# Kernel optimization log

Hardware: AMD Instinct MI355X
Metric: run time of the kernel (lower is better)

## Reference

```python
"""One inference step of a 4-layer hybrid streaming encoder trunk (chunk-causal, CHUNK = 64).

Layer i uses token mixer (i mod 3): 0 = differential attention, 1 = multi-scale retention,
2 = causal chunked spatial-gating MLP. Each layer is a single pre-RMSNorm sub-layer whose
mixer branch carries its own SiLU gate path (Mamba-block style widening); there is no
separate channel mixer.

Inputs:
  x_prompt      (BATCH, SEQ, D_MODEL)          first SEQ frames of BATCH new streams (positions 0..SEQ-1)
  x_sample      (DEC_BATCH, DEC_SEQ, D_MODEL)  next frames of DEC_BATCH running streams (positions PAST_LEN..)
  cache_k_attn  (N_A, DEC_BATCH, PAST_LEN, 2*A_HEADS, A_HD)  post-QK-norm, post-rotary keys of diff-attn layers
  cache_v_attn  (N_A, DEC_BATCH, PAST_LEN, A_HEADS, A_VD)    values of diff-attn layers
  state_ret     (N_B, DEC_BATCH, R_HEADS, R_DK, R_DV)        retention recurrent state
  followed by the weights (see setup_inputs).

Output tuple:
  (y_prompt      (BATCH, SEQ, D_MODEL),
   y_sample      (DEC_BATCH, DEC_SEQ, D_MODEL),
   new_k_attn_prompt (N_A, BATCH, SEQ, 2*A_HEADS, A_HD),
   new_v_attn_prompt (N_A, BATCH, SEQ, A_HEADS, A_VD),
   new_k_attn_sample (N_A, DEC_BATCH, DEC_SEQ, 2*A_HEADS, A_HD),
   new_v_attn_sample (N_A, DEC_BATCH, DEC_SEQ, A_HEADS, A_VD),
   new_state_ret_prompt (N_B, BATCH, R_HEADS, R_DK, R_DV),
   new_state_ret_sample (N_B, DEC_BATCH, R_HEADS, R_DK, R_DV),
   new_v_mix_sample (N_C, DEC_BATCH, DEC_SEQ, M_W))   normalised v rows opening a new 128-chunk
"""
import math
import jax, jax.numpy as jnp
from jax import lax

D_MODEL = 2048
BATCH = 1
SEQ = 16384
DEPTH = 4
DEC_BATCH = 8
DEC_SEQ = 64
PAST_LEN = 2048

CHUNK = 64
N_MIXERS = 3
ROPE_THETA = 10000.0
EPS = 1e-6

A_HD = 64
A_VD = 2 * A_HD
A_HEADS = D_MODEL // A_VD
A_W = A_HEADS * A_VD
Q_BLOCK = 128

R_DK = 256
R_HEADS = D_MODEL // R_DK
R_DV = 2 * R_DK
R_QK = R_HEADS * R_DK
R_V = R_HEADS * R_DV

M_CHUNK = 128
M_GROUPS = 8
M_W = 2 * D_MODEL
M_GD = M_W // M_GROUPS

N_A = (DEPTH + 2) // 3
N_B = (DEPTH + 1) // 3
N_C = DEPTH // 3


def rms_norm(x, w):
    xf = x.astype(jnp.float32)
    y = xf * lax.rsqrt(jnp.mean(xf * xf, axis=-1, keepdims=True) + EPS)
    return (y * w.astype(jnp.float32)).astype(x.dtype)


def rms_norm_plain(x):
    xf = x.astype(jnp.float32)
    return xf * lax.rsqrt(jnp.mean(xf * xf, axis=-1, keepdims=True) + EPS)


def split_heads(x, heads):
    return x.reshape(x.shape[:-1] + (heads, x.shape[-1] // heads))


def rope(x, pos):
    d = x.shape[-1]
    inv = ROPE_THETA ** (-jnp.arange(0, d, 2, dtype=jnp.float32) / d)
    ang = pos.astype(jnp.float32)[:, None] * inv[None, :]
    cos = jnp.cos(ang)[None, :, None, :]
    sin = jnp.sin(ang)[None, :, None, :]
    xf = x.astype(jnp.float32)
    x1, x2 = xf[..., : d // 2], xf[..., d // 2:]
    return jnp.concatenate([x1 * cos - x2 * sin, x2 * cos + x1 * sin], axis=-1).astype(x.dtype)


def diff_lambda(lq1, lk1, lq2, lk2, lam_init):
    f = lambda a: a.astype(jnp.float32)
    return jnp.exp(jnp.sum(f(lq1) * f(lk1))) - jnp.exp(jnp.sum(f(lq2) * f(lk2))) + lam_init


def diff_project(h, pos, w_in, q_gain, k_gain):
    z = h @ w_in
    q, k, v, g = jnp.split(z, 4, axis=-1)
    q = rope(rms_norm(split_heads(q, 2 * A_HEADS), q_gain), pos)
    k = rope(rms_norm(split_heads(k, 2 * A_HEADS), k_gain), pos)
    v = split_heads(v, A_HEADS)
    return q, k, v, g


def diff_attend(q, k, v, q_pos, k_pos, lam):
    b, t = q.shape[:2]
    s_len = k.shape[1]
    sc = jnp.einsum('bthd,bshd->bhts', q.astype(jnp.float32), k.astype(jnp.float32)) * (A_HD ** -0.5)
    visible = k_pos[None, :] < ((q_pos // CHUNK + 1) * CHUNK)[:, None]
    sc = jnp.where(visible[None, None], sc, -jnp.inf)
    p = jax.nn.softmax(sc, axis=-1).reshape(b, A_HEADS, 2, t, s_len)
    a = p[:, :, 0] - lam * p[:, :, 1]
    return jnp.einsum('bhts,bshe->bthe', a, v.astype(jnp.float32))


def diff_output(o, g, sub_gain, lam_init, w_out):
    o = rms_norm(o, sub_gain) * (1.0 - lam_init)
    o = o.reshape(o.shape[:2] + (A_W,)).astype(g.dtype) * jax.nn.silu(g)
    return o @ w_out


def diff_attn_prompt(h, pos, w_in, w_out, q_gain, k_gain, lam, lam_init, sub_gain):
    q, k, v, g = diff_project(h, pos, w_in, q_gain, k_gain)
    b, s = h.shape[:2]
    nb = s // Q_BLOCK
    qb = jnp.moveaxis(q.reshape(b, nb, Q_BLOCK, 2 * A_HEADS, A_HD), 1, 0)
    pb = pos.reshape(nb, Q_BLOCK)
    o = lax.map(lambda blk: diff_attend(blk[0], k, v, blk[1], pos, lam), (qb, pb))
    o = jnp.moveaxis(o, 0, 1).reshape(b, s, A_HEADS, A_VD)
    return diff_output(o, g, sub_gain, lam_init, w_out), k, v


def diff_attn_sample(h, pos, k_past, v_past, w_in, w_out, q_gain, k_gain, lam, lam_init, sub_gain):
    q, k, v, g = diff_project(h, pos, w_in, q_gain, k_gain)
    k_all = jnp.concatenate([k_past.astype(k.dtype), k], axis=1)
    v_all = jnp.concatenate([v_past.astype(v.dtype), v], axis=1)
    k_pos = jnp.arange(k_all.shape[1], dtype=jnp.int32)
    o = diff_attend(q, k_all, v_all, pos, k_pos, lam)
    return diff_output(o, g, sub_gain, lam_init, w_out), k, v


def ret_log_gamma():
    return jnp.log1p(-(2.0 ** (-5.0 - jnp.arange(R_HEADS, dtype=jnp.float32))))


def ret_project(h, pos, w_in):
    z = h @ w_in
    q, k, v, g = jnp.split(z, [R_QK, 2 * R_QK, 2 * R_QK + R_V], axis=-1)
    q = rope(split_heads(q, R_HEADS), pos)
    k = rope(split_heads(k, R_HEADS), pos) * (R_DK ** -0.5)
    v = split_heads(v, R_HEADS)
    return q, k, v, g


def retention_chunk(state, q, k, v):
    L = q.shape[1]
    lg = ret_log_gamma()
    idx = jnp.arange(L, dtype=jnp.float32)
    diff = idx[:, None] - idx[None, :]
    decay = jnp.where(diff >= 0, jnp.exp(lg[:, None, None] * jnp.maximum(diff, 0.0)), 0.0)
    qf, kf, vf = q.astype(jnp.float32), k.astype(jnp.float32), v.astype(jnp.float32)
    inner = jnp.einsum('bihd,bjhd->bhij', qf, kf) * decay[None]
    o = jnp.einsum('bhij,bjhe->bihe', inner, vf)
    cross_decay = jnp.exp(lg[None, :] * (idx[:, None] + 1.0))
    o = o + jnp.einsum('bihd,bhde->bihe', qf, state) * cross_decay[None, :, :, None]
    k_decay = jnp.exp(lg[:, None] * (L - 1.0 - idx[None, :]))
    new_state = state * jnp.exp(lg * L)[None, :, None, None] + jnp.einsum('bjhd,bjhe,hj->bhde', kf, vf, k_decay)
    return new_state, o


def ret_output(o, g, w_out):
    o = rms_norm_plain(o)
    o = o.reshape(o.shape[:2] + (R_V,)).astype(g.dtype) * jax.nn.silu(g)
    return o @ w_out


def retention_prompt(h, pos, w_in, w_out):
    q, k, v, g = ret_project(h, pos, w_in)
    b, s = h.shape[:2]
    nc = s // CHUNK
    to_chunks = lambda a: jnp.moveaxis(a.reshape((b, nc, CHUNK) + a.shape[2:]), 1, 0)
    s0 = jnp.zeros((b, R_HEADS, R_DK, R_DV), jnp.float32)
    s_fin, o = lax.scan(lambda st, xs: retention_chunk(st, xs[0], xs[1], xs[2]), s0,
                        (to_chunks(q), to_chunks(k), to_chunks(v)))
    o = jnp.moveaxis(o, 0, 1).reshape(b, s, R_HEADS, R_DV)
    return ret_output(o, g, w_out), s_fin


def retention_sample(h, pos, state, w_in, w_out):
    q, k, v, g = ret_project(h, pos, w_in)
    s_new, o = retention_chunk(state.astype(jnp.float32), q, k, v)
    return ret_output(o, g, w_out), s_new


def cmlp_branch(h, w_in, w_out, v_gain, w_s, b_s, chunk_len):
    z = h @ w_in
    u, v, g = jnp.split(z, 3, axis=-1)
    v = rms_norm(jax.nn.gelu(v), v_gain)
    b, s = h.shape[:2]
    nc = s // chunk_len
    vc = v.reshape(b, nc, chunk_len, M_GROUPS, M_GD)
    w = jnp.tril(w_s[:, :chunk_len, :chunk_len])
    mix = jnp.einsum('gij,bcjgd->bcigd', w, vc) + b_s[:, :chunk_len].T[None, None, :, :, None]
    y = jax.nn.gelu(u) * mix.reshape(b, s, M_W).astype(u.dtype) * jax.nn.silu(g)
    return y @ w_out, v


def setup_inputs(seed: int = 0) -> dict:
    key = jax.random.key(seed)
    ks = jax.random.split(key, 24)
    nrm = lambda k, shape, scale: jax.random.normal(k, shape, jnp.float32) * scale
    gain = lambda k, shape: 1.0 + 0.01 * jax.random.normal(k, shape, jnp.float32)
    return {
        "x_prompt": nrm(ks[0], (BATCH, SEQ, D_MODEL), 1.0),
        "x_sample": nrm(ks[1], (DEC_BATCH, DEC_SEQ, D_MODEL), 1.0),
        "cache_k_attn": nrm(ks[2], (N_A, DEC_BATCH, PAST_LEN, 2 * A_HEADS, A_HD), 1.0),
        "cache_v_attn": nrm(ks[3], (N_A, DEC_BATCH, PAST_LEN, A_HEADS, A_VD), 1.0),
        "state_ret": nrm(ks[4], (N_B, DEC_BATCH, R_HEADS, R_DK, R_DV), 0.1),
        "norm_w": gain(ks[5], (DEPTH, D_MODEL)),
        "a_w_in": nrm(ks[6], (N_A, D_MODEL, 4 * A_W), D_MODEL ** -0.5),
        "a_w_out": nrm(ks[7], (N_A, A_W, D_MODEL), A_W ** -0.5),
        "a_q_gain": gain(ks[8], (N_A, A_HD)),
        "a_k_gain": gain(ks[9], (N_A, A_HD)),
        "a_lam_q1": nrm(ks[10], (N_A, A_HD), 0.1),
        "a_lam_k1": nrm(ks[11], (N_A, A_HD), 0.1),
        "a_lam_q2": nrm(ks[12], (N_A, A_HD), 0.1),
        "a_lam_k2": nrm(ks[13], (N_A, A_HD), 0.1),
        "a_sub_gain": gain(ks[14], (N_A, A_VD)),
        "r_w_in": nrm(ks[15], (N_B, D_MODEL, 2 * R_QK + 2 * R_V), D_MODEL ** -0.5),
        "r_w_out": nrm(ks[16], (N_B, R_V, D_MODEL), R_V ** -0.5),
        "c_w_in": nrm(ks[17], (N_C, D_MODEL, 3 * M_W), D_MODEL ** -0.5),
        "c_w_out": nrm(ks[18], (N_C, M_W, D_MODEL), M_W ** -0.5),
        "c_v_gain": gain(ks[19], (N_C, M_W)),
        "c_w_s": nrm(ks[20], (N_C, M_GROUPS, M_CHUNK, M_CHUNK), M_CHUNK ** -0.5),
        "c_b_s": 1.0 + nrm(ks[21], (N_C, M_GROUPS, M_CHUNK), 0.1),
    }


def reference(x_prompt, x_sample, cache_k_attn, cache_v_attn, state_ret, norm_w,
              a_w_in, a_w_out, a_q_gain, a_k_gain, a_lam_q1, a_lam_k1, a_lam_q2, a_lam_k2, a_sub_gain,
              r_w_in, r_w_out, c_w_in, c_w_out, c_v_gain, c_w_s, c_b_s):
    hp, hs = x_prompt, x_sample
    s_len = x_prompt.shape[1]
    dec_len = x_sample.shape[1]
    past = cache_k_attn.shape[2]
    pos_p = jnp.arange(s_len, dtype=jnp.int32)
    pos_s = past + jnp.arange(dec_len, dtype=jnp.int32)

    kp_l, vp_l, ks_l, vs_l = [], [], [], []
    sp_l, ss_l, vm_l = [], [], []
    for i in range(DEPTH):
        kind = i % N_MIXERS
        j = i // N_MIXERS
        np_in = rms_norm(hp, norm_w[i])
        ns_in = rms_norm(hs, norm_w[i])
        if kind == 0:
            lam_init = 0.8 - 0.6 * math.exp(-0.3 * i)
            lam = diff_lambda(a_lam_q1[j], a_lam_k1[j], a_lam_q2[j], a_lam_k2[j], lam_init)
            yp, kp, vp = diff_attn_prompt(np_in, pos_p, a_w_in[j], a_w_out[j], a_q_gain[j], a_k_gain[j],
                                          lam, lam_init, a_sub_gain[j])
            ys, kn, vn = diff_attn_sample(ns_in, pos_s, cache_k_attn[j], cache_v_attn[j], a_w_in[j], a_w_out[j],
                                          a_q_gain[j], a_k_gain[j], lam, lam_init, a_sub_gain[j])
            kp_l.append(kp); vp_l.append(vp); ks_l.append(kn); vs_l.append(vn)
        elif kind == 1:
            yp, st_p = retention_prompt(np_in, pos_p, r_w_in[j], r_w_out[j])
            ys, st_s = retention_sample(ns_in, pos_s, state_ret[j], r_w_in[j], r_w_out[j])
            sp_l.append(st_p); ss_l.append(st_s)
        else:
            yp, _ = cmlp_branch(np_in, c_w_in[j], c_w_out[j], c_v_gain[j], c_w_s[j], c_b_s[j], M_CHUNK)
            ys, v_s = cmlp_branch(ns_in, c_w_in[j], c_w_out[j], c_v_gain[j], c_w_s[j], c_b_s[j], dec_len)
            vm_l.append(v_s)
        hp = hp + yp.astype(hp.dtype)
        hs = hs + ys.astype(hs.dtype)

    return (hp, hs, jnp.stack(kp_l), jnp.stack(vp_l), jnp.stack(ks_l), jnp.stack(vs_l),
            jnp.stack(sp_l), jnp.stack(ss_l), jnp.stack(vm_l))
```

## Files before the change

### kernel.hip

```cpp
#include <hip/hip_runtime.h>
#include <cstdio>
#include <cstdint>

namespace pg8 {
#define PG8_LAS __attribute__((address_space(3)))
typedef unsigned short bf16_t;
typedef short bf16x8 __attribute__((ext_vector_type(8)));
typedef float f32x4 __attribute__((ext_vector_type(4)));
typedef unsigned u32x4 __attribute__((ext_vector_type(4)));
constexpr int BM = 256, BK = 64, HALF = 128, HTB = HALF * BK * 2, STAGE_BYTES = 8 * HTB, NXCD = 8, WGM = 8;

__host__ __device__ __forceinline__ int lds_byte(int r, int c) { const int st = (r >> 4) * 2 + (c >> 5), rr = r & 15, cc = c & 31, ob = rr * 64 + cc * 2; return st * 1024 + (ob ^ (((ob >> 9) & 1) << 5)); }
__host__ __device__ __forceinline__ void stage_rc(int b, int& R, int& C) { const int st = b / 1024, sb = b % 1024, swz = sb ^ (((sb >> 9) & 1) << 5); R = (st >> 1) * 16 + swz / 64; C = (st & 1) * 32 + (swz % 64) / 2; }
__host__ __device__ __forceinline__ int perm32(int rho) { const int n = rho >> 4, i = rho & 15; return 8 * (i >> 2) + 4 * n + (i & 3); }

struct Unit { int pm, pn; const char* a; const char* b; };
struct GemmP { int lda, ldb, nt; };

struct StaticOrder {
    int nM, nN, nwg, G, c; const char* A; const char* B; size_t ta, tb;
    __host__ __device__ void init(int nM_, int nN_, int G_, int c_, const void* A_, const void* B_, int lda, int ldb) { nM = nM_; nN = nN_; nwg = nM * nN; G = G_; c = c_; A = (const char*)A_; B = (const char*)B_; ta = (size_t)BM * lda * 2; tb = (size_t)BM * ldb * 2; }
    __host__ __device__ bool next(int i, Unit& u) const {
        const long L = (long)i * G + c; if (L >= nwg) return false;
        int wgid = (int)L; { const int q = nwg / NXCD, r = nwg % NXCD, xcd = wgid % NXCD, off = wgid / NXCD; wgid = (xcd < r ? xcd * (q + 1) : r * (q + 1) + (xcd - r) * q) + off; }
        const int nig = WGM * nN, gid = wgid / nig, fm = gid * WGM, gsz = (nM - fm) < WGM ? (nM - fm) : WGM;
        u.pm = fm + ((wgid % nig) % gsz); u.pn = (wgid % nig) / gsz; u.a = A + (size_t)u.pm * ta; u.b = B + (size_t)u.pn * tb; return true;
    }
    __device__ __forceinline__ void a_ready(const Unit&) const {}
    __device__ __forceinline__ void done(const Unit&) const {}
};

__device__ __forceinline__ unsigned cvt_pk_bf16(float lo, float hi) { unsigned r; asm volatile("v_cvt_pk_bf16_f32 %0, %1, %2" : "=v"(r) : "v"(lo), "v"(hi)); return r; }

struct EpiStoreBf16 {
    static constexpr int BMODE = 1;
    bf16_t* O; int ldc;
    __device__ __forceinline__ void operator()(const f32x4 (&acc)[2][2][4][2], const Unit& u, int wr, int wc, int fr, int fq) const {
        const int row0 = u.pm * BM + wr * 64 + fr; const int col0 = u.pn * BM + wc * 32 + 8 * fq;
#pragma unroll
        for (int ai = 0; ai < 2; ++ai)
#pragma unroll
            for (int m = 0; m < 4; ++m) { bf16_t* rowp = O + (size_t)(row0 + ai * HALF + m * 16) * ldc + col0;
#pragma unroll
                for (int bj = 0; bj < 2; ++bj) { const f32x4 v0 = acc[ai][bj][m][0], v1 = acc[ai][bj][m][1];
                    u32x4 w; w.x = cvt_pk_bf16(v0[0], v0[1]); w.y = cvt_pk_bf16(v0[2], v0[3]); w.z = cvt_pk_bf16(v1[0], v1[1]); w.w = cvt_pk_bf16(v1[2], v1[3]);
                    *(u32x4*)(rowp + bj * HALF) = w; } }
    }
};
struct EpiResid {
    static constexpr int BMODE = 0;
    const float* base_p; const float* base_s; float* out; int split;
    __device__ __forceinline__ void operator()(const f32x4 (&acc)[2][2][4][2], const Unit& u, int wr, int wc, int fr, int fq) const {
        const int col0 = u.pn * BM + wc * 32 + 4 * fq;
#pragma unroll
        for (int ai = 0; ai < 2; ++ai)
#pragma unroll
            for (int m = 0; m < 4; ++m) { const int r = u.pm * BM + ai * HALF + wr * 64 + m * 16 + fr;
                const float* bp = (r < split) ? base_p + (size_t)r * 2048 : base_s + (size_t)(r - split) * 2048; float* op = out + (size_t)r * 2048;
#pragma unroll
                for (int bj = 0; bj < 2; ++bj)
#pragma unroll
                    for (int n = 0; n < 2; ++n) { const int c = col0 + bj * HALF + n * 16; const f32x4 bs = *(const f32x4*)(bp + c); *(f32x4*)(op + c) = bs + acc[ai][bj][m][n]; }
                if (m & 1) asm volatile("" ::: "memory"); }
    }
};

template <class Epi, class Sched, bool ALIGN_EPI = true>
__device__ __forceinline__ void gemm_phase(PG8_LAS unsigned char* lds, const GemmP g, const Sched& S, const Epi& E) {
    int tid = threadIdx.x; asm volatile("" : "+v"(tid));
    const int wid = __builtin_amdgcn_readfirstlane(tid >> 6), lane = tid & 63, wr = wid >> 2, wc = wid & 3, fr = lane & 15, fq = lane >> 4;
    const int nt = g.nt;
    unsigned voffA[2], voffB[2];
#pragma unroll
    for (int i = 0; i < 2; ++i) { int R, C; stage_rc(tid * 16 + i * 8192, R, C); const int Rb = Epi::BMODE == 2 ? (64 * (R >> 5) + perm32(R & 31)) : Epi::BMODE == 1 ? ((R & ~31) + perm32(R & 31)) : R;
        voffA[i] = (unsigned)(R * g.lda + C) * 2u; voffB[i] = (unsigned)(Rb * g.ldb + C) * 2u; }
    const size_t kstep = (size_t)(BK * 2);
    const size_t hstepA = (size_t)HALF * g.lda * 2, hstepB = (size_t)(Epi::BMODE == 2 ? 32 : HALF) * g.ldb * 2;
    const unsigned ldsw = (unsigned)wid * 1024u;
    const int aoff = lds_byte(wr * 64 + fr, fq * 8), boff = lds_byte(wc * 32 + fr, fq * 8);
#define PG8_SA(b, h) (((b) * 2 + (h)) * HTB)
#define PG8_SB(b, h) ((4 + (b) * 2 + (h)) * HTB)
#define PG8_STAGE(bufoff, gbase, voff) do { _Pragma("unroll") for (int _i = 0; _i < 2; ++_i) \
        __builtin_amdgcn_global_load_lds((const unsigned*)((const char*)(gbase) + (voff)[_i]), (PG8_LAS unsigned*)(lds + (bufoff) + ldsw + _i * 8192), 16, 0, 0); } while (0)
#define PG8_LDA(dst, b, h) do { _Pragma("unroll") for (int m = 0; m < 4; ++m) _Pragma("unroll") for (int k = 0; k < 2; ++k) dst[m][k] = *(const PG8_LAS bf16x8*)(lds + PG8_SA(b, h) + aoff + m * 2048 + k * 1024); } while (0)
#define PG8_LDB(dst, b, h) do { _Pragma("unroll") for (int n = 0; n < 2; ++n) _Pragma("unroll") for (int k = 0; k < 2; ++k) dst[n][k] = *(const PG8_LAS bf16x8*)(lds + PG8_SB(b, h) + boff + n * 2048 + k * 1024); } while (0)
#define PG8_MMA(ai, bj, At, Bt) do { __builtin_amdgcn_s_setprio(1); _Pragma("unroll") for (int m = 0; m < 4; ++m) _Pragma("unroll") for (int n = 0; n < 2; ++n) _Pragma("unroll") for (int k = 0; k < 2; ++k) \
        acc[ai][bj][m][n] = __builtin_amdgcn_mfma_f32_16x16x32_bf16(Bt[n][k], At[m][k], acc[ai][bj][m][n], 0, 0, 0); __builtin_amdgcn_s_setprio(0); } while (0)
#define PG8_WAIT_V(n) asm volatile("s_waitcnt vmcnt(" #n ")" ::: "memory")
#define PG8_WAIT_L(n) asm volatile("s_waitcnt lgkmcnt(" #n ")" ::: "memory")
#define PG8_BAR __builtin_amdgcn_s_barrier()
#define PG8_SCHED __builtin_amdgcn_sched_barrier(0)
    Unit cur, nxt; int ui = 0;
    if (!S.next(0, cur)) return;
    f32x4 acc[2][2][4][2];
#pragma unroll
    for (int a = 0; a < 2; ++a)
#pragma unroll
        for (int b = 0; b < 2; ++b)
#pragma unroll
            for (int m = 0; m < 4; ++m)
#pragma unroll
                for (int n = 0; n < 2; ++n) acc[a][b][m][n] = (f32x4){0.f, 0.f, 0.f, 0.f};
    bf16x8 At[4][2], B0[2][2], B1[2][2];
    const char* cA = cur.a; const char* cB = cur.b;
    S.a_ready(cur);
    PG8_STAGE(PG8_SB(0, 0), cB, voffB); PG8_STAGE(PG8_SB(0, 1), cB + hstepB, voffB); PG8_STAGE(PG8_SA(0, 0), cA, voffA); PG8_STAGE(PG8_SA(0, 1), cA + hstepA, voffA);
    if (wr == 1) PG8_BAR;
    PG8_WAIT_V(2); PG8_BAR;
    PG8_STAGE(PG8_SB(1, 0), cB + kstep, voffB); PG8_STAGE(PG8_SA(1, 0), cA + kstep, voffA); PG8_STAGE(PG8_SB(1, 1), cB + hstepB + kstep, voffB);
    PG8_WAIT_V(6); PG8_BAR;
    for (;;) {
        const bool has_next = S.next(ui + 1, nxt);
        const char* nA = has_next ? nxt.a : cA; const char* nB = has_next ? nxt.b : cB;
        for (int t = 0; t < nt; t += 2) {
            const bool last = (t == nt - 2);
            const char* a1 = cA + (size_t)(t + 1) * kstep;
            const char* a2 = last ? nA : cA + (size_t)(t + 2) * kstep; const char* b2 = last ? nB : cB + (size_t)(t + 2) * kstep;
            const char* a3 = a2 + kstep; const char* b3 = b2 + kstep;
            if (last && has_next) S.a_ready(nxt);
            PG8_LDB(B0, 0, 0); PG8_LDB(B1, 0, 1); PG8_SCHED; PG8_LDA(At, 0, 0); PG8_STAGE(PG8_SA(1, 1), a1 + hstepA, voffA);
            PG8_WAIT_V(8); PG8_WAIT_L(0); PG8_BAR; PG8_MMA(0, 0, At, B0); PG8_MMA(0, 1, At, B1); PG8_BAR; PG8_SCHED;
            PG8_LDA(At, 0, 1); PG8_STAGE(PG8_SB(0, 0), b2, voffB); PG8_STAGE(PG8_SB(0, 1), b2 + hstepB, voffB); PG8_STAGE(PG8_SA(0, 0), a2, voffA);
            PG8_WAIT_V(8); PG8_WAIT_L(0); PG8_BAR; PG8_MMA(1, 0, At, B0); PG8_MMA(1, 1, At, B1); PG8_BAR; PG8_SCHED;
            PG8_LDB(B0, 1, 0); PG8_LDB(B1, 1, 1); PG8_SCHED; PG8_LDA(At, 1, 0); PG8_STAGE(PG8_SA(0, 1), a2 + hstepA, voffA);
            PG8_WAIT_V(8); PG8_WAIT_L(0); PG8_BAR; PG8_MMA(0, 0, At, B0); PG8_MMA(0, 1, At, B1); PG8_BAR; PG8_SCHED;
            PG8_LDA(At, 1, 1); PG8_STAGE(PG8_SB(1, 0), b3, voffB); PG8_STAGE(PG8_SB(1, 1), b3 + hstepB, voffB); PG8_STAGE(PG8_SA(1, 0), a3, voffA);
            PG8_WAIT_V(8); PG8_WAIT_L(0); PG8_BAR; PG8_MMA(1, 0, At, B0); PG8_MMA(1, 1, At, B1); PG8_BAR; PG8_SCHED;
        }
        if constexpr (ALIGN_EPI) { if (wr == 0) PG8_BAR; }
        E(acc, cur, wr, wc, fr, fq); S.done(cur);
        if (!has_next) break;
#pragma unroll
        for (int a = 0; a < 2; ++a)
#pragma unroll
            for (int b = 0; b < 2; ++b)
#pragma unroll
                for (int m = 0; m < 4; ++m)
#pragma unroll
                    for (int n = 0; n < 2; ++n) acc[a][b][m][n] = (f32x4){0.f, 0.f, 0.f, 0.f};
        cur = nxt; cA = nA; cB = nB; ++ui;
        if constexpr (ALIGN_EPI) { if (wr == 1) PG8_BAR; }
    }
    PG8_WAIT_V(0);
    if constexpr (!ALIGN_EPI) { if (wr == 0) PG8_BAR; }
    PG8_BAR;
#undef PG8_SA
#undef PG8_SB
#undef PG8_STAGE
#undef PG8_LDA
#undef PG8_LDB
#undef PG8_MMA
#undef PG8_WAIT_V
#undef PG8_WAIT_L
#undef PG8_BAR
#undef PG8_SCHED
}
}

constexpr int NWAVES = 8, NTHR = 512;
constexpr int DM = 2048, MP = 16384, MS = 512, MT = MP + MS, PAST = 2048, DECL = 64, NB = 8;
constexpr int KCROWS = PAST + DECL;
constexpr float EPS = 1e-6f;
constexpr float LOG2E = 1.4426950408889634f;
constexpr float C2 = 0.125f * LOG2E;

enum { I_XP = 0, I_XS, I_CK, I_CV, I_SR, I_NW, I_AWIN, I_AWOUT, I_AQG, I_AKG, I_LQ1, I_LK1, I_LQ2, I_LK2, I_ASG, I_RWIN, I_RWOUT, I_CWIN, I_CWOUT, I_CVG, I_CWS, I_CBS, N_IN };
constexpr size_t O_YP = 0, O_YS = O_YP + (size_t)MP * DM, O_KP = O_YS + (size_t)MS * DM, O_VP = O_KP + 2 * (size_t)MP * DM, O_KS = O_VP + 2 * (size_t)MP * DM, O_VS = O_KS + 2 * (size_t)MS * DM,
                 O_SP = O_VS + 2 * (size_t)MS * DM, O_SS = O_SP + (size_t)8 * 256 * 512, O_VM = O_SS + (size_t)NB * 8 * 256 * 512, O_END = O_VM + (size_t)MS * 4096;

constexpr size_t MiB = 1u << 20;
constexpr size_t WS_CTL = 0, CTL_ZERO_BYTES = 1 * MiB;
constexpr size_t WS_WAIN0 = 8 * MiB, WS_WAOUT0 = 40 * MiB, WS_WRIN = 48 * MiB, WS_WROUT = 96 * MiB, WS_WCIN = 112 * MiB, WS_WCOUT = 160 * MiB, WS_WAIN1 = 176 * MiB, WS_WAOUT1 = 208 * MiB;
constexpr size_t WS_XN = 216 * MiB, WS_Z = 282 * MiB;
constexpr size_t WS_QS = 546 * MiB, WS_KP = 612 * MiB, WS_VP = 676 * MiB, WS_KC = 740 * MiB, WS_VC = 806 * MiB, WS_AOA = 872 * MiB;
constexpr size_t WS_KT = 112 * MiB, WS_RG = 282 * MiB, WS_QP = 414 * MiB, WS_KN = 546 * MiB, WS_VS = 612 * MiB, WS_ORET = 900 * MiB;
constexpr size_t WS_GU = 282 * MiB, WS_SG = 414 * MiB, WS_GVT = 546 * MiB, WS_WM = 678 * MiB, WS_SSQ = 744 * MiB, WS_GVS = 752 * MiB;
constexpr size_t WS_GA = 282 * MiB;
constexpr size_t WS_TABR = 1040 * MiB, WS_TABA = 1056 * MiB, WS_END = 1060 * MiB;

#define GAS __attribute__((address_space(1)))
#define LAS __attribute__((address_space(3)))
typedef unsigned short bf16;
typedef unsigned v4u __attribute__((ext_vector_type(4)));
typedef unsigned v2u __attribute__((ext_vector_type(2)));
typedef float f32x4 __attribute__((ext_vector_type(4)));
typedef GAS unsigned gu32;
#define RLX_AGENT __ATOMIC_RELAXED, __HIP_MEMORY_SCOPE_AGENT
#define LDS_WAIT() asm volatile("s_waitcnt lgkmcnt(0)" ::: "memory")
#define VM_WAIT() asm volatile("s_waitcnt vmcnt(0)" ::: "memory")
__device__ __forceinline__ unsigned f2bf(float f) { unsigned u = __builtin_bit_cast(unsigned, f); return (u + 0x7fffu + ((u >> 16) & 1u)) >> 16; }
__device__ __forceinline__ unsigned pk2(float lo, float hi) { return f2bf(lo) | (f2bf(hi) << 16); }
__device__ __forceinline__ float bf2f(unsigned short b) { return __builtin_bit_cast(float, (unsigned)b << 16); }
__device__ __forceinline__ float bflo(unsigned w) { return __builtin_bit_cast(float, w << 16); }
__device__ __forceinline__ float bfhi(unsigned w) { return __builtin_bit_cast(float, w & 0xffff0000u); }
__device__ __forceinline__ float silu_f(float x) { return x / (1.f + __expf(-x)); }
__device__ __forceinline__ float gelu_tanh_f(float x) { const float u = 0.7978845608028654f * (x + 0.044715f * x * x * x); return x / (1.f + __expf(-2.f * u)); }
__device__ __forceinline__ float wave_sum(float v) {
#pragma unroll
    for (int o = 1; o < 64; o <<= 1) v += __shfl_xor(v, o);
    return v;
}
__device__ __forceinline__ void rope_cs(int pos, int i, int nf, float& c, float& s) {
    const float inv = exp2f(-(float)i / (float)nf * 13.287712379549449f);
    const double a = (double)pos * (double)inv * 0.15915494309189535;
    const float r = (float)(a - floor(a));
    c = __builtin_amdgcn_cosf(r); s = __builtin_amdgcn_sinf(r);
}

#define XB_TMO      128
#define XB_XCNT(j)  (256  + 64 * (j))
#define XB_XSUB(j)  (1280 + 64 * (j))
#define XB_XGEN(j)  (2304 + 64 * (j))
#define XB_TOP      3328
#define XB_TOPGEN   3392
#define XCD_BAR_WORDS 3456
#define XB_SPIN_CAP (1u << 22)
__device__ __forceinline__ unsigned xb_ld(unsigned* p)              { return __hip_atomic_load(p, __ATOMIC_RELAXED, __HIP_MEMORY_SCOPE_AGENT); }
__device__ __forceinline__ unsigned xb_add(unsigned* p, unsigned v) { return __hip_atomic_fetch_add(p, v, __ATOMIC_RELAXED, __HIP_MEMORY_SCOPE_AGENT); }
__device__ __forceinline__ unsigned xb_xcc_id() { return (unsigned)__builtin_amdgcn_s_getreg((3 << 11) | 20) & 0xFu; }
#define XB_SPIN(cond, bar) do { unsigned _sp = 0; while (cond) { __builtin_amdgcn_s_sleep(1); \
    if ((++_sp & 255u) == 0u) { if (xb_ld(&(bar)[XB_TMO])) break; if (_sp > XB_SPIN_CAP) { atomicAdd(&(bar)[XB_TMO], 1u); break; } } } } while (0)
struct XcdBarrier { unsigned* bar; unsigned x; volatile LAS unsigned* st; };
__device__ __forceinline__ XcdBarrier xcd_barrier_post(unsigned* bar, volatile LAS unsigned* st) {
    XcdBarrier b; b.bar = bar; b.x = xb_xcc_id(); b.st = st;
    if (threadIdx.x == 0) (void)xb_add(&bar[XB_XCNT(b.x)], 1u);
    return b;
}
__device__ __forceinline__ void xcd_barrier_complete(unsigned* bar, unsigned x, unsigned& nloc, unsigned& nx) {
    const unsigned G = gridDim.x * gridDim.y * gridDim.z;
    unsigned sum, cnt, mine, sp = 0u;
    for (;;) {
        sum = 0u; cnt = 0u; mine = 0u;
#pragma unroll
        for (unsigned j = 0; j < 16; ++j) { const unsigned c = xb_ld(&bar[XB_XCNT(j)]); sum += c; cnt += (c > 0u) ? 1u : 0u; mine = (j == x) ? c : mine; }
        if (sum == G) break;
        __builtin_amdgcn_s_sleep(1);
        if ((++sp & 255u) == 0u) { if (xb_ld(&bar[XB_TMO])) break; if (sp > XB_SPIN_CAP) { atomicAdd(&bar[XB_TMO], 1u); break; } }
    }
    nloc = mine > 0u ? mine : 1u; nx = cnt > 0u ? cnt : 1u;
}
__device__ __forceinline__ void xcd_barrier(const XcdBarrier& b) {
    asm volatile("s_waitcnt vmcnt(0)" ::: "memory");
    __syncthreads();
    if (threadIdx.x == 0) {
        unsigned* bar = b.bar;
        __builtin_amdgcn_s_waitcnt(0);
        unsigned nloc = b.st[0], nx = b.st[1];
        if (nloc == 0u) { xcd_barrier_complete(bar, b.x, nloc, nx); b.st[0] = nloc; b.st[1] = nx; }
        const unsigned old = xb_add(&bar[XB_XSUB(b.x)], 1u);
        const unsigned gen = old / nloc;
        if (old + 1u == (gen + 1u) * nloc) {
            __builtin_amdgcn_fence(__ATOMIC_RELEASE, "agent");
            asm volatile("s_waitcnt vmcnt(0)" ::: "memory");
            const unsigned og = xb_add(&bar[XB_TOP], 1u);
            const unsigned tg = og / nx;
            if (og + 1u == (tg + 1u) * nx) xb_add(&bar[XB_TOPGEN], 1u);
            else XB_SPIN(xb_ld(&bar[XB_TOPGEN]) == tg, bar);
            __builtin_amdgcn_fence(__ATOMIC_ACQUIRE, "agent");
            xb_add(&bar[XB_XGEN(b.x)], 1u);
            asm volatile("s_waitcnt vmcnt(0)" ::: "memory");
        } else {
            XB_SPIN(xb_ld(&bar[XB_XGEN(b.x)]) == gen, bar);
            __builtin_amdgcn_fence(__ATOMIC_ACQUIRE, "agent");
            asm volatile("s_waitcnt vmcnt(0)" ::: "memory");
        }
    }
    __syncthreads();
}

constexpr int RING_OFF = 0, RING_BYTES = 139264;
constexpr int MISC_OFF = RING_BYTES;
constexpr int LDS_BYTES = 147456;
struct Args { const float* in[N_IN]; float* out; unsigned char* ws; int ph_lo, ph_hi; };
struct Frame {
    LAS unsigned char* lds; int tid, lane, wave, G, bid;
    const float* const* in; float* out; unsigned char* ws;
};

__device__ __forceinline__ void p0_transpose_item(const float* W, int K, int N, bf16* WT, LAS float* scr, int item, int lane) {
    const int nblk = N / 32, kb = item / nblk, nb = item % nblk, k0 = 64 * kb, n0 = 32 * nb;
#pragma unroll 8
    for (int i = 0; i < 32; ++i) { const int kk = 2 * i + (lane >> 5); scr[kk * 33 + (lane & 31)] = W[(size_t)(k0 + kk) * N + n0 + (lane & 31)]; }
    LDS_WAIT(); asm volatile("" ::: "memory");
    const int c = lane & 7;
#pragma unroll
    for (int j = 0; j < 4; ++j) { const int n = (lane >> 3) + 8 * j; const LAS float* s = scr + (8 * c) * 33 + n;
        v4u o; o.x = pk2(s[0 * 33], s[1 * 33]); o.y = pk2(s[2 * 33], s[3 * 33]); o.z = pk2(s[4 * 33], s[5 * 33]); o.w = pk2(s[6 * 33], s[7 * 33]);
        *(GAS v4u*)(WT + (size_t)(n0 + n) * K + k0 + 8 * c) = o; }
    LDS_WAIT(); asm volatile("" ::: "memory");
}
__device__ __forceinline__ void transpose_weight(Frame& F, const float* W, int K, int N, bf16* WT) {
    LAS float* scr = (LAS float*)(F.lds + RING_OFF + F.wave * 16384);
    const int gw = F.bid * NWAVES + F.wave, NGW = F.G * NWAVES, nitems = (K / 64) * (N / 32);
    for (int it = gw; it < nitems; it += NGW) p0_transpose_item(W, K, N, WT, scr, it, F.lane);
}
__device__ __forceinline__ void norm_rows(Frame& F, const float* src_p, const float* src_s, const float* w, bf16* XN) {
    const int gw = F.bid * NWAVES + F.wave, NGW = F.G * NWAVES;
    for (int m = gw; m < MT; m += NGW) {
        const float* xrow = (m < MP) ? src_p + (size_t)m * DM : src_s + (size_t)(m - MP) * DM;
        const GAS f32x4* xr = (const GAS f32x4*)xrow + F.lane; const GAS f32x4* wr = (const GAS f32x4*)w + F.lane;
        f32x4 v[8]; float s = 0.f;
#pragma unroll
        for (int j = 0; j < 8; ++j) { v[j] = xr[64 * j]; s += (v[j].x * v[j].x + v[j].y * v[j].y) + (v[j].z * v[j].z + v[j].w * v[j].w); }
        const float rstd = 1.f / sqrtf(wave_sum(s) * (1.f / DM) + EPS);
        GAS v2u* o8 = (GAS v2u*)(XN + (size_t)m * DM) + F.lane;
#pragma unroll
        for (int j = 0; j < 8; ++j) { const f32x4 g = wr[64 * j]; v2u o; o.x = pk2(v[j].x * rstd * g.x, v[j].y * rstd * g.y); o.y = pk2(v[j].z * rstd * g.z, v[j].w * rstd * g.w); o8[64 * j] = o; }
    }
}
__device__ __forceinline__ void cache_cvt(Frame& F, const float* ck, const float* cv, bf16* KC, bf16* VC) {
    const size_t nvec = (size_t)NB * PAST * DM / 4;
    const size_t gt = (size_t)F.bid * NTHR + F.tid, NG = (size_t)F.G * NTHR;
    for (size_t i = gt; i < 2 * nvec; i += NG) {
        const bool isv = i >= nvec; const size_t e = (isv ? i - nvec : i) * 4;
        const size_t brow = e / DM, col = e % DM, b = brow / PAST, t = brow % PAST;
        const f32x4 x = *(const GAS f32x4*)((isv ? cv : ck) + e);
        v2u o; o.x = pk2(x.x, x.y); o.y = pk2(x.z, x.w);
        *(GAS v2u*)((isv ? VC : KC) + ((b * KCROWS + t) * DM + col)) = o;
    }
}
__device__ __forceinline__ int tw_chunks(int K, int N) { return (K / 64) * (N / 32) / 64; }
__device__ __forceinline__ void tw_run(Frame& F, const float* W, int K, int N, bf16* WT, int c) {
    LAS float* scr = (LAS float*)(F.lds + RING_OFF + F.wave * 16384);
#pragma unroll 1
    for (int i = 0; i < 8; ++i) p0_transpose_item(W, K, N, WT, scr, c * 64 + F.wave * 8 + i, F.lane);
}
constexpr int CC_CHUNKS = 2 * (NB * PAST * DM / 4) / 8192;
__device__ __forceinline__ void cc_run(Frame& F, const float* ck, const float* cv, bf16* KC, bf16* VC, int c) {
    const size_t nvec = (size_t)NB * PAST * DM / 4;
#pragma unroll 4
    for (int k = 0; k < 16; ++k) { const size_t i = (size_t)c * 8192 + k * NTHR + F.tid;
        const bool isv = i >= nvec; const size_t e = (isv ? i - nvec : i) * 4; const size_t brow = e / DM, col = e % DM, b = brow / PAST, t = brow % PAST;
        const f32x4 x = *(const GAS f32x4*)((isv ? cv : ck) + e); v2u o; o.x = pk2(x.x, x.y); o.y = pk2(x.z, x.w);
        *(GAS v2u*)((isv ? VC : KC) + ((b * KCROWS + t) * DM + col)) = o; }
}
constexpr int TR_CHUNKS = MP * 128 / 8192;
__device__ __forceinline__ void tr_run(Frame& F, float* tab, int c) {
#pragma unroll 1
    for (int k = 0; k < 16; ++k) { const size_t e = (size_t)c * 8192 + k * NTHR + F.tid; float cs, sn; rope_cs((int)(e >> 7), (int)(e & 127), 128, cs, sn); tab[2 * e] = cs; tab[2 * e + 1] = sn; }
}
__device__ __forceinline__ int row_pos(int row) { return row < MP ? row : PAST + ((row - MP) & 63); }

struct EpiAIn {
    static constexpr int BMODE = 2;
    pg8::bf16_t *Qs, *KP, *VP, *KC, *VC, *GA; float *okp, *ovp, *oks, *ovs; const float* tab; const float* qg; const float* kg;
    __device__ __forceinline__ void operator()(const pg8::f32x4 (&acc)[2][2][4][2], const pg8::Unit& u, int wr, int wc, int fr, int fq) const {
        asm volatile("" : "+v"(fr), "+v"(fq));
        const int pn = u.pn, pm = u.pm, typ = pn >> 3, cl = ((pn & 7) * 4 + wc) * 64 + 8 * fq;
        float g1[8], g2[8];
        if (typ < 2) { const float* gp = (typ == 0 ? qg : kg) + 8 * fq; const pg8::f32x4 a = *(const pg8::f32x4*)gp, b = *(const pg8::f32x4*)(gp + 4), c = *(const pg8::f32x4*)(gp + 32), d = *(const pg8::f32x4*)(gp + 36);
#pragma unroll
            for (int e = 0; e < 4; ++e) { g1[e] = a[e]; g1[4 + e] = b[e]; g2[e] = c[e]; g2[4 + e] = d[e]; } }
#pragma unroll
        for (int ai = 0; ai < 2; ++ai)
#pragma unroll
            for (int m = 0; m < 4; ++m) {
                const int i = ai * 128 + wr * 64 + m * 16 + fr; const size_t row = (size_t)pm * 256 + i;
                float x1[8], x2[8];
#pragma unroll
                for (int e = 0; e < 4; ++e) { x1[e] = acc[ai][0][m][0][e]; x1[4 + e] = acc[ai][0][m][1][e]; x2[e] = acc[ai][1][m][0][e]; x2[4 + e] = acc[ai][1][m][1][e]; }
                size_t drow; pg8::bf16_t* dk; pg8::bf16_t* dv; float* fk; float* fv;
                if (pm < 64) { drow = row; dk = KP; dv = VP; fk = okp + row * DM; fv = ovp + row * DM; }
                else { const int s_ = (int)(row - MP); drow = (size_t)(s_ >> 6) * KCROWS + PAST + (s_ & 63); dk = KC; dv = VC; fk = oks + (size_t)s_ * DM; fv = ovs + (size_t)s_ * DM; }
                if (typ < 2) {
                    float ss = 0.f;
#pragma unroll
                    for (int k = 0; k < 8; ++k) ss += x1[k] * x1[k] + x2[k] * x2[k];
                    ss += __shfl_xor(ss, 16); ss += __shfl_xor(ss, 32);
                    const float rstd = 1.f / sqrtf(ss * (1.f / 64.f) + EPS);
                    const int pos = pm < 64 ? (int)row : PAST + (i & 63);
                    const float* tp = tab + ((size_t)pos * 32 + 8 * fq) * 2; float o1[8], o2[8];
#pragma unroll
                    for (int q4 = 0; q4 < 4; ++q4) { const pg8::f32x4 t = *(const pg8::f32x4*)(tp + 4 * q4);
#pragma unroll
                        for (int z = 0; z < 2; ++z) { const int k = 2 * q4 + z; const float c = t[2 * z], s = t[2 * z + 1], y1 = x1[k] * rstd * g1[k], y2 = x2[k] * rstd * g2[k]; o1[k] = y1 * c - y2 * s; o2[k] = y2 * c + y1 * s; } }
                    if (typ == 0) { v4u w1, w2;
                        w1.x = pk2(o1[0] * C2, o1[1] * C2); w1.y = pk2(o1[2] * C2, o1[3] * C2); w1.z = pk2(o1[4] * C2, o1[5] * C2); w1.w = pk2(o1[6] * C2, o1[7] * C2);
                        w2.x = pk2(o2[0] * C2, o2[1] * C2); w2.y = pk2(o2[2] * C2, o2[3] * C2); w2.z = pk2(o2[4] * C2, o2[5] * C2); w2.w = pk2(o2[6] * C2, o2[7] * C2);
                        *(v4u*)(Qs + row * DM + cl) = w1; *(v4u*)(Qs + row * DM + cl + 32) = w2;
                    } else { v4u w1, w2;
                        w1.x = pk2(o1[0], o1[1]); w1.y = pk2(o1[2], o1[3]); w1.z = pk2(o1[4], o1[5]); w1.w = pk2(o1[6], o1[7]);
                        w2.x = pk2(o2[0], o2[1]); w2.y = pk2(o2[2], o2[3]); w2.z = pk2(o2[4], o2[5]); w2.w = pk2(o2[6], o2[7]);
                        *(v4u*)(dk + drow * DM + cl) = w1; *(v4u*)(dk + drow * DM + cl + 32) = w2;
                        *(pg8::f32x4*)(fk + cl) = (pg8::f32x4){o1[0], o1[1], o1[2], o1[3]}; *(pg8::f32x4*)(fk + cl + 4) = (pg8::f32x4){o1[4], o1[5], o1[6], o1[7]};
                        *(pg8::f32x4*)(fk + cl + 32) = (pg8::f32x4){o2[0], o2[1], o2[2], o2[3]}; *(pg8::f32x4*)(fk + cl + 36) = (pg8::f32x4){o2[4], o2[5], o2[6], o2[7]}; }
                } else { v4u w1, w2;
                    w1.x = pk2(x1[0], x1[1]); w1.y = pk2(x1[2], x1[3]); w1.z = pk2(x1[4], x1[5]); w1.w = pk2(x1[6], x1[7]);
                    w2.x = pk2(x2[0], x2[1]); w2.y = pk2(x2[2], x2[3]); w2.z = pk2(x2[4], x2[5]); w2.w = pk2(x2[6], x2[7]);
                    if (typ == 2) { *(v4u*)(dv + drow * DM + cl) = w1; *(v4u*)(dv + drow * DM + cl + 32) = w2;
                        *(pg8::f32x4*)(fv + cl) = (pg8::f32x4){x1[0], x1[1], x1[2], x1[3]}; *(pg8::f32x4*)(fv + cl + 4) = (pg8::f32x4){x1[4], x1[5], x1[6], x1[7]};
                        *(pg8::f32x4*)(fv + cl + 32) = (pg8::f32x4){x2[0], x2[1], x2[2], x2[3]}; *(pg8::f32x4*)(fv + cl + 36) = (pg8::f32x4){x2[4], x2[5], x2[6], x2[7]}; }
                    else { *(v4u*)(GA + row * DM + cl) = w1; *(v4u*)(GA + row * DM + cl + 32) = w2; }
                }
                if (m & 1) asm volatile("" ::: "memory");
            }
    }
};
__device__ __forceinline__ void attn_table(Frame& F, float* tab) {
    const size_t gt = (size_t)F.bid * NTHR + F.tid, NG = (size_t)F.G * NTHR;
    for (size_t e = gt; e < (size_t)MP * 32; e += NG) { float c, s; rope_cs((int)(e >> 5), (int)(e & 31), 32, c, s); tab[2 * e] = c; tab[2 * e + 1] = s; }
}
namespace dattn {
typedef short bf16x8 __attribute__((ext_vector_type(8)));
typedef short s16x4 __attribute__((ext_vector_type(4)));
typedef short v4i16_t __attribute__((ext_vector_type(4)));
typedef float f32x16 __attribute__((ext_vector_type(16)));
typedef unsigned u32x4 __attribute__((ext_vector_type(4)));
typedef __attribute__((address_space(3))) const char* lds_cptr;
constexpr int RINGB = 98304, WSF_OFF = RINGB, XCHB = 18432, STP = 144;
__device__ __forceinline__ int crow(int r, int hi) { return (r & 3) + 8 * (r >> 2) + 4 * hi; }
__device__ __forceinline__ void glds16(const void* gsrc, unsigned lds_dst) { unsigned keep;
    asm volatile("s_mov_b32 %0, m0\n\ts_mov_b32 m0, %2\n\ts_nop 0\n\tglobal_load_lds_dwordx4 %1, off\n\ts_mov_b32 m0, %0" : "=&s"(keep) : "v"(gsrc), "s"(lds_dst) : "memory"); }
typedef float f32x2_t __attribute__((ext_vector_type(2))); typedef __bf16 bf16x2_t __attribute__((ext_vector_type(2)));
__device__ __forceinline__ unsigned cvtpk_s(float lo, float hi) { f32x2_t v = {lo, hi}; bf16x2_t b = __builtin_convertvector(v, bf16x2_t); return __builtin_bit_cast(unsigned, b); }
#define DA_WAIT_BAR(N) asm volatile("s_waitcnt vmcnt(" #N ") lgkmcnt(0)\n\ts_barrier" ::: "memory")
__device__ __forceinline__ s16x4 vtr(lds_cptr p) { return __builtin_bit_cast(s16x4, __builtin_amdgcn_ds_read_tr16_b64_v4i16((__attribute__((address_space(3))) v4i16_t*)p)); }
struct Unit { const bf16* Q; const bf16* K; const bf16* V; const bf16* G; bf16* AO; int NT; int full; int dma0; };

constexpr int KSLOT = 16384, VSLOT = 16384, VRING = 3 * KSLOT;
#define DA_SBAR() __builtin_amdgcn_sched_barrier(0)
#define DA_PIN(x) asm volatile("" : "+v"(x))
#define DA_MFMA(a, b, c) __builtin_amdgcn_mfma_f32_32x32x16_bf16(a, b, c, 0, 0, 0)
template <bool QK, bool PV, int VAR>
__device__ __forceinline__ void step(lds_cptr kpn, lds_cptr vp, const bf16x8 (&qr)[4], bf16x8 (&kf)[8], f32x16 (&o)[4], u32x4 (&pw)[4], float& l_reg) {
    f32x16 C0 = f32x16{}, C1 = f32x16{};
    s16x4 vlo[4], vhi[4];
#define DA_FOFF(f) ((((f) & 3) * 4096) + (((f) >> 2) * 1024))
#pragma unroll
    for (int a = 0; a < 8; ++a) {
        if constexpr (PV) { if (a >= 4) { vlo[a - 4] = vtr(vp + DA_FOFF(a - 4)); vhi[a - 4] = vtr(vp + DA_FOFF(a - 4) + 512); DA_SBAR(); } }
        if constexpr (QK) {
            if (a & 1) C1 = (a < 2) ? DA_MFMA(kf[a], qr[a >> 1], f32x16{}) : DA_MFMA(kf[a], qr[a >> 1], C1);
            else       C0 = (a < 2) ? DA_MFMA(kf[a], qr[a >> 1], f32x16{}) : DA_MFMA(kf[a], qr[a >> 1], C0);
            DA_SBAR();
        }
    }
    u32x4 pwn[4]; pwn[0] = u32x4{}; pwn[1] = u32x4{}; pwn[2] = u32x4{}; pwn[3] = u32x4{};
    float s0 = 0.f, s1 = 0.f;
#pragma unroll
    for (int p = 0; p < 16; ++p) {
        if constexpr (PV) {
            const bf16x8 vf = (bf16x8){vlo[p & 3][0], vlo[p & 3][1], vlo[p & 3][2], vlo[p & 3][3], vhi[p & 3][0], vhi[p & 3][1], vhi[p & 3][2], vhi[p & 3][3]};
            if (VAR != 3) o[p & 3] = DA_MFMA(__builtin_bit_cast(bf16x8, pw[p >> 2]), vf, o[p & 3]); else { o[p & 3][0] += __builtin_bit_cast(float, (int)vf[0] | ((int)vf[4] << 16)); }
            if (p < 12) { vlo[p & 3] = vtr(vp + DA_FOFF(p + 4)); vhi[p & 3] = vtr(vp + DA_FOFF(p + 4) + 512); }
        }
        if constexpr (QK) {
            float e0, e1;
            if (VAR == 2) { if (p < 8) { e0 = C0[2 * p]; e1 = C0[2 * p + 1]; } else { e0 = C1[2 * p - 16]; e1 = C1[2 * p - 15]; } }
            else if (p < 8) { e0 = __builtin_amdgcn_exp2f(C0[2 * p]); e1 = __builtin_amdgcn_exp2f(C0[2 * p + 1]); }
            else       { e0 = __builtin_amdgcn_exp2f(C1[2 * p - 16]); e1 = __builtin_amdgcn_exp2f(C1[2 * p - 15]); }
            s0 += e0; s1 += e1; pwn[p >> 2][p & 3] = cvtpk_s(e0, e1);
            DA_PIN(s0); DA_PIN(s1); DA_PIN(pwn[p >> 2]);
            if (p >= 8) { const int j = p - 8; kf[j] = *(const __attribute__((address_space(3))) bf16x8*)(kpn + (j >> 1) * 2048 + (j & 1) * 512); }
        }
        DA_SBAR();
    }
    if constexpr (QK) { l_reg += s0 + s1; pw[0] = pwn[0]; pw[1] = pwn[1]; pw[2] = pwn[2]; pw[3] = pwn[3]; }
#undef DA_FOFF
}

template <int VAR>
__device__ __forceinline__ void attn_unit(const Unit& u, char* shm, float lam, float one_m_li, const float* sub_gain) {
    int tid = threadIdx.x; asm volatile("" : "+v"(tid));
    const int lane = tid & 63, r32 = lane & 31, hi = lane >> 5; const int wid = __builtin_amdgcn_readfirstlane(tid >> 6), s = wid >> 2, g = wid & 3;
    const int NT = u.NT; const int wt = u.full ? (g < 2 ? NT - 1 : NT) : (g < 2 ? NT : 0);
    const unsigned lds0 = (unsigned)(uintptr_t)shm;
    float* wsf = (float*)(shm + WSF_OFF) + wid * 64;
    const bf16* ksrc = u.K + (long)lane * DM + wid * 8;
    const bf16* vsrc = u.V + (long)(16 * (wid & 3) + (lane >> 2)) * DM + (wid >> 2) * 32 + (lane & 3) * 8;
    const unsigned kdst = lds0 + wid * 1024, vdst = lds0 + VRING + wid * 1024;
#define DA_DMA_K(t, slot) do { const int tt_ = u.dma0 ? 0 : (t) < NT ? (t) : NT - 1; const bf16* kp_ = ksrc + (long)tt_ * 64 * DM; \
        glds16(kp_, (unsigned)__builtin_amdgcn_readfirstlane(kdst + (slot) * KSLOT)); glds16(kp_ + 64, (unsigned)__builtin_amdgcn_readfirstlane(kdst + 8192 + (slot) * KSLOT)); } while (0)
#define DA_DMA_V(t, slot) do { const int tt_ = u.dma0 ? 0 : (t) < NT ? (t) : NT - 1; const bf16* vp_ = vsrc + (long)tt_ * 64 * DM; \
        glds16(vp_, (unsigned)__builtin_amdgcn_readfirstlane(vdst + (slot) * VSLOT)); glds16(vp_ + 64, (unsigned)__builtin_amdgcn_readfirstlane(vdst + 8192 + (slot) * VSLOT)); } while (0)
    const lds_cptr shm3 = (lds_cptr)shm;
    const lds_cptr kp0 = shm3 + s * 8192 + hi * 1024 + r32 * 16;
    const lds_cptr vp0 = shm3 + VRING + ((lane >> 4) & 1) * 32 + (lane & 3) * 8 + (4 * hi + ((lane & 15) >> 2)) * 64;
    DA_DMA_K(0, 0); DA_DMA_K(1, 1); DA_DMA_K(2, 2); DA_DMA_V(0, 0);
    bf16x8 qr[4];
    { const bf16* Qw = u.Q + (long)(32 * g + r32) * DM + s * 64;
#pragma unroll
      for (int d0 = 0; d0 < 4; ++d0) qr[d0] = (wt > 0) ? *reinterpret_cast<const bf16x8*>(Qw + d0 * 16 + hi * 8) : (bf16x8){0, 0, 0, 0, 0, 0, 0, 0}; }
    asm volatile("" : "+v"(qr[0]), "+v"(qr[1]), "+v"(qr[2]), "+v"(qr[3]));
    f32x16 o[4]; o[0] = f32x16{}; o[1] = f32x16{}; o[2] = f32x16{}; o[3] = f32x16{};
    float l_reg = 0.f;
    u32x4 pw[4]; pw[0] = u32x4{}; pw[1] = u32x4{}; pw[2] = u32x4{}; pw[3] = u32x4{};
    DA_WAIT_BAR(0);
    bf16x8 kf[8];
#pragma unroll
    for (int j = 0; j < 8; ++j) kf[j] = *(const __attribute__((address_space(3))) bf16x8*)(kp0 + (j >> 1) * 2048 + (j & 1) * 512);
    int ks_cur = 0  , vs_prev = 2  ;
    for (int t = 0; t <= NT; ++t) {
        DA_WAIT_BAR(4);
        const int ks_next = (ks_cur == 2) ? 0 : ks_cur + 1, vs_cur = (vs_prev == 2) ? 0 : vs_prev + 1, vs_next = (vs_cur == 2) ? 0 : vs_cur + 1;
        DA_DMA_K(t + 3, ks_cur); DA_DMA_V(t + 1, vs_next);
        const lds_cptr kpn = kp0 + ks_next * KSLOT; const lds_cptr vp = vp0 + vs_prev * VSLOT;
        if (t < wt) { if (t > 0) step<true, true, VAR>(kpn, vp, qr, kf, o, pw, l_reg); else step<true, false, VAR>(kpn, vp, qr, kf, o, pw, l_reg); }
        else if (t == wt && t > 0) step<false, true, VAR>(kpn, vp, qr, kf, o, pw, l_reg);
        ks_cur = ks_next; vs_prev = vs_cur;
    }
    { auto rr = __builtin_amdgcn_permlane32_swap(__float_as_uint(l_reg), __float_as_uint(l_reg), false, false); l_reg = __uint_as_float(rr[0]) + __uint_as_float(rr[1]); }
    if (hi == 0) wsf[r32] = l_reg;
    DA_WAIT_BAR(0);
    float rli[16];
#pragma unroll
    for (int r = 0; r < 16; ++r) { const float lq = wsf[crow(r, hi)]; rli[r] = (s == 0 ? 1.f : -lam) / lq; }
    int le = lane; asm volatile("" : "+v"(le));
    const int r32e = le & 31, hie = le >> 5;
    float* xch = (float*)(shm + g * XCHB);
    if (s == 1 && wt > 0) {
#pragma unroll
        for (int db = 0; db < 4; ++db)
#pragma unroll
            for (int r = 0; r < 16; ++r) xch[(db * 16 + r) * 64 + le] = o[db][r] * rli[r];
    }
    DA_WAIT_BAR(0);
    if (s == 0 && wt > 0) {
#pragma unroll
        for (int db = 0; db < 4; ++db)
#pragma unroll
            for (int r = 0; r < 16; ++r) o[db][r] = o[db][r] * rli[r] + xch[(db * 16 + r) * 64 + le];
        asm volatile("s_waitcnt lgkmcnt(0)" ::: "memory");
#pragma unroll
        for (int db = 0; db < 4; ++db)
#pragma unroll
            for (int r = 0; r < 16; ++r) xch[crow(r, hie) * STP + 32 * db + r32e] = o[db][r];
        asm volatile("s_waitcnt lgkmcnt(0)" ::: "memory");
        const int row = le >> 1, half = le & 1;
        float v[64]; float ss = 0.f;
#pragma unroll
        for (int k = 0; k < 16; ++k) { const f32x4 x = *(const f32x4*)(xch + row * STP + half * 64 + 4 * k); v[4 * k] = x.x; v[4 * k + 1] = x.y; v[4 * k + 2] = x.z; v[4 * k + 3] = x.w; ss += (x.x * x.x + x.y * x.y) + (x.z * x.z + x.w * x.w); }
        ss += __shfl_xor(ss, 1);
        const float sc = one_m_li / sqrtf(ss * (1.f / 128.f) + EPS);
        const bf16* gp = u.G + (long)(32 * g + row) * DM + half * 64; bf16* op = u.AO + (long)(32 * g + row) * DM + half * 64; const float* sg = sub_gain + half * 64;
#pragma unroll
        for (int k = 0; k < 8; ++k) { const v4u g4 = *(const v4u*)(gp + 8 * k); const f32x4 ga = *(const f32x4*)(sg + 8 * k), gb = *(const f32x4*)(sg + 8 * k + 4);
            const float gg[8] = {bflo(g4.x), bfhi(g4.x), bflo(g4.y), bfhi(g4.y), bflo(g4.z), bfhi(g4.z), bflo(g4.w), bfhi(g4.w)};
            const float gn[8] = {ga.x, ga.y, ga.z, ga.w, gb.x, gb.y, gb.z, gb.w}; float y[8];
#pragma unroll
            for (int e = 0; e < 8; ++e) y[e] = v[8 * k + e] * sc * gn[e] * silu_f(gg[e]);
            v4u w; w.x = pk2(y[0], y[1]); w.y = pk2(y[2], y[3]); w.z = pk2(y[4], y[5]); w.w = pk2(y[6], y[7]);
            *(v4u*)(op + 8 * k) = w; }
    }
    DA_WAIT_BAR(0);
#undef DA_DMA_K
#undef DA_DMA_V
}
}
template <int VAR = 0>
__device__ __forceinline__ void attn_fast(Frame& F, const bf16* Qs, const bf16* KP, const bf16* VP, const bf16* KC, const bf16* VC, const bf16* GA  , bf16* AO,
                                          float lam, float one_m_li, const float* sub_gain, int dma0 = 0) {
    const int NU = 2048 + 16 * NB;
    const bool xcd = (F.G == 256);
    for (int i = 0;; ++i) {
        int qb, h, b = -1;
        if (xcd) { const int x = F.bid & 7, r = F.bid >> 3;
            if (i < 8) { h = x + 8 * (i >> 2); qb = 127 - ((i & 3) * 32 + ((i & 1) ? 31 - r : r)); }
            else if (i == 8 && r < 16) { h = x + 8 * (r >> 3); b = r & 7; qb = 0; }
            else break;
        } else { const int idx = i * F.G + ((i & 1) ? F.G - 1 - F.bid : F.bid); if (idx >= NU) break;
            if (idx < 2048) { qb = 127 - (idx >> 4); h = idx & 15; } else { const int j = idx - 2048; b = j >> 4; h = j & 15; qb = 0; } }
        dattn::Unit u; u.dma0 = dma0;
        if (b < 0) { const long row0 = 128L * qb;
            u.Q = Qs + row0 * DM + h * 128; u.K = KP + h * 128; u.V = VP + h * 128; u.G = GA + row0 * DM + h * 128; u.AO = AO + row0 * DM + h * 128; u.NT = 2 * qb + 2; u.full = 1; }
        else { const long row0 = MP + 64L * b;
            u.Q = Qs + row0 * DM + h * 128; u.K = KC + (long)b * KCROWS * DM + h * 128; u.V = VC + (long)b * KCROWS * DM + h * 128; u.G = GA + row0 * DM + h * 128; u.AO = AO + row0 * DM + h * 128; u.NT = KCROWS / 64; u.full = 0; }
        dattn::attn_unit<VAR>(u, (char*)F.lds + RING_OFF, lam, one_m_li, sub_gain);
    }
}
constexpr int RBLK = 72;
__device__ __forceinline__ float ret_lg2(int h) { return log2f(1.f - exp2f(-5.f - (float)h)); }
struct EpiRet {
    static constexpr int BMODE = 0;
    pg8::bf16_t* QP; pg8::bf16_t* KN; pg8::bf16_t* KT; pg8::bf16_t* VS; pg8::bf16_t* RG; const float* tab;
    __device__ __forceinline__ void operator()(const pg8::f32x4 (&acc)[2][2][4][2], const pg8::Unit& u, int wr, int wc, int fr, int fq) const {
        asm volatile("" : "+v"(fr), "+v"(fq));
        const int pn = u.pn, pm = u.pm;
#pragma unroll
        for (int ai = 0; ai < 2; ++ai)
#pragma unroll
            for (int m = 0; m < 4; ++m) {
                const int i = ai * 128 + wr * 64 + m * 16 + fr; const size_t row = (size_t)pm * 256 + i;
                const int J = pm < 64 ? pm : 64 + 4 * (pm - 64) + (i >> 6), jj = pm < 64 ? i : (i & 63), pos = pm < 64 ? (int)row : PAST + (i & 63);
                if (pn < 16) {
                    const int h = pn & 7; const bool isk = pn >= 8; const float sc = isk ? 0.0625f : 1.f;
#pragma unroll
                    for (int n = 0; n < 2; ++n) { const int c1 = wc * 32 + n * 16 + 4 * fq;
                        const pg8::f32x4 t0 = *(const pg8::f32x4*)(tab + ((size_t)pos * 128 + c1) * 2), t1 = *(const pg8::f32x4*)(tab + ((size_t)pos * 128 + c1) * 2 + 4);
                        const pg8::f32x4 x1 = acc[ai][0][m][n], x2 = acc[ai][1][m][n];
                        const float cs[4] = {t0[0], t0[2], t1[0], t1[2]}, sn[4] = {t0[1], t0[3], t1[1], t1[3]}; float o1[4], o2[4];
#pragma unroll
                        for (int e = 0; e < 4; ++e) { o1[e] = (x1[e] * cs[e] - x2[e] * sn[e]) * sc; o2[e] = (x2[e] * cs[e] + x1[e] * sn[e]) * sc; }
                        v2u w1, w2; w1.x = pk2(o1[0], o1[1]); w1.y = pk2(o1[2], o1[3]); w2.x = pk2(o2[0], o2[1]); w2.y = pk2(o2[2], o2[3]);
                        if (!isk) { pg8::bf16_t* p = QP + row * 4096 + h * 512 + 256 + c1; *(v2u*)p = w1; *(v2u*)(p + 128) = w2; }
                        else { pg8::bf16_t* p = KN + row * 2048 + h * 256 + c1; *(v2u*)p = w1; *(v2u*)(p + 128) = w2;
                            pg8::bf16_t* t = KT + ((size_t)(J * 8 + h) * 256 + c1) * 256 + jj;
#pragma unroll
                            for (int e = 0; e < 4; ++e) { t[(size_t)e * 256] = (pg8::bf16_t)f2bf(o1[e]); t[(size_t)(128 + e) * 256] = (pg8::bf16_t)f2bf(o2[e]); } } }
                } else if (pn < 32) {
                    const int h = (pn - 16) >> 1, half = (pn - 16) & 1; const float f = exp2f(-(float)(1 + jj) * ret_lg2(h));
#pragma unroll
                    for (int bj = 0; bj < 2; ++bj)
#pragma unroll
                        for (int n = 0; n < 2; ++n) { const int dv = half * 256 + bj * 128 + wc * 32 + n * 16 + 4 * fq; pg8::bf16_t* t = VS + ((size_t)(J * 8 + h) * 512 + dv) * 512 + jj;
#pragma unroll
                            for (int e = 0; e < 4; ++e) t[(size_t)e * 512] = (pg8::bf16_t)f2bf(acc[ai][bj][m][n][e] * f); }
                } else {
#pragma unroll
                    for (int bj = 0; bj < 2; ++bj)
#pragma unroll
                        for (int n = 0; n < 2; ++n) { const int c = (pn - 32) * 256 + bj * 128 + wc * 32 + n * 16 + 4 * fq; const pg8::f32x4 x = acc[ai][bj][m][n];
                            v2u w; w.x = pk2(x[0], x[1]); w.y = pk2(x[2], x[3]); *(v2u*)(RG + row * 4096 + c) = w; }
                }
            }
    }
};
__device__ __forceinline__ size_t ret_row0(int J) { return J < 64 ? (size_t)256 * J : (size_t)MP + 64 * (J - 64); }
struct RetQKOrder {
    int G, c; const char* QP; const char* KN;
    __device__ __forceinline__ bool next(int i, pg8::Unit& u) const { const int L = i * G + c; if (L >= RBLK * 8) return false; const int J = L >> 3, h = L & 7; const size_t r0 = ret_row0(J);
        u.pm = J; u.pn = h; u.a = QP + (r0 * 4096 + h * 512 + 256) * 2; u.b = KN + (r0 * 2048 + h * 256) * 2; return true; }
    __device__ __forceinline__ void a_ready(const pg8::Unit&) const {}
    __device__ __forceinline__ void done(const pg8::Unit&) const {}
};
struct EpiRetQK {
    static constexpr int BMODE = 1;
    pg8::bf16_t* QP;
    __device__ __forceinline__ void operator()(const pg8::f32x4 (&acc)[2][2][4][2], const pg8::Unit& u, int wr, int wc, int fr, int fq) const {
        asm volatile("" : "+v"(fr), "+v"(fq));
        const int J = u.pm, h = u.pn, nv = J < 64 ? 256 : 64; const size_t r0 = ret_row0(J);
#pragma unroll
        for (int ai = 0; ai < 2; ++ai)
#pragma unroll
            for (int m = 0; m < 4; ++m) { const int i = ai * 128 + wr * 64 + m * 16 + fr;
                if (i < nv) {
#pragma unroll
                    for (int bj = 0; bj < 2; ++bj) { const int j0 = bj * 128 + wc * 32 + 8 * fq; const pg8::f32x4 v0 = acc[ai][bj][m][0], v1 = acc[ai][bj][m][1]; float x[8] = {v0[0], v0[1], v0[2], v0[3], v1[0], v1[1], v1[2], v1[3]};
#pragma unroll
                        for (int k = 0; k < 8; ++k) x[k] = (j0 + k <= i) ? x[k] : 0.f;
                        v4u w; w.x = pk2(x[0], x[1]); w.y = pk2(x[2], x[3]); w.z = pk2(x[4], x[5]); w.w = pk2(x[6], x[7]);
                        *(v4u*)(QP + (r0 + i) * 4096 + h * 512 + j0) = w; } } }
    }
};
struct RetOOrder {
    int G, c; const char* QP; const char* VS;
    __device__ __forceinline__ bool next(int i, pg8::Unit& u) const { const int L = i * G + c; if (L >= RBLK * 16) return false; const int J = L >> 4, r = L & 15, h = r >> 1, half = r & 1; const size_t r0 = ret_row0(J);
        u.pm = J; u.pn = r; u.a = QP + (r0 * 4096 + h * 512) * 2; u.b = VS + (((size_t)(J * 8 + h) * 512 + half * 256) * 512) * 2; return true; }
    __device__ __forceinline__ void a_ready(const pg8::Unit&) const {}
    __device__ __forceinline__ void done(const pg8::Unit&) const {}
};
struct EpiRetO {
    static constexpr int BMODE = 1;
    pg8::bf16_t* O;
    __device__ __forceinline__ void operator()(const pg8::f32x4 (&acc)[2][2][4][2], const pg8::Unit& u, int wr, int wc, int fr, int fq) const {
        asm volatile("" : "+v"(fr), "+v"(fq));
        const int J = u.pm, h = u.pn >> 1, half = u.pn & 1, nv = J < 64 ? 256 : 64; const size_t r0 = ret_row0(J); const float lg = ret_lg2(h);
#pragma unroll
        for (int ai = 0; ai < 2; ++ai)
#pragma unroll
            for (int m = 0; m < 4; ++m) { const int i = ai * 128 + wr * 64 + m * 16 + fr;
                if (i < nv) { const float f = exp2f((float)(i + 1) * lg);
#pragma unroll
                    for (int bj = 0; bj < 2; ++bj) { const int j0 = bj * 128 + wc * 32 + 8 * fq; const pg8::f32x4 v0 = acc[ai][bj][m][0] * f, v1 = acc[ai][bj][m][1] * f;
                        v4u w; w.x = pk2(v0[0], v0[1]); w.y = pk2(v0[2], v0[3]); w.z = pk2(v1[0], v1[1]); w.w = pk2(v1[2], v1[3]);
                        *(v4u*)(O + (r0 + i) * 4096 + h * 512 + half * 256 + j0) = w; } } }
    }
};
__device__ __forceinline__ void ret_scan(Frame& F, const bf16* KT, bf16* VS, const float* state_in, float* osp, float* oss) {
    typedef short bf16x8 __attribute__((ext_vector_type(8)));
    const int lane = F.lane, j = lane & 15, kg = lane >> 4, w = F.wave;
    for (int it = F.bid; it < 256; it += F.G) {
        const int h = it >> 5, dv0 = (it & 31) * 16, dk0 = w * 32; const float lg = ret_lg2(h), g256 = exp2f(256.f * lg), g64 = exp2f(64.f * lg);
        f32x4 acc[2]; acc[0] = (f32x4){0.f, 0.f, 0.f, 0.f}; acc[1] = acc[0];
        for (int J = 0; J < RBLK; ++J) {
            const size_t bh = (size_t)(J * 8 + h);
            if (J >= 64) { const float* si = state_in + ((size_t)(J - 64) * 8 + h) * 256 * 512;
#pragma unroll
                for (int nt = 0; nt < 2; ++nt)
#pragma unroll
                    for (int e = 0; e < 4; ++e) acc[nt][e] = si[(size_t)(dk0 + 16 * nt + j) * 512 + dv0 + 4 * kg + e]; }
#pragma unroll
            for (int nt = 0; nt < 2; ++nt)
#pragma unroll
                for (int e = 0; e < 4; ++e) VS[(bh * 512 + dv0 + 4 * kg + e) * 512 + 256 + dk0 + 16 * nt + j] = (bf16)f2bf(acc[nt][e]);
            const int nks = J < 64 ? 8 : 2;
            const bf16* xp = VS + (bh * 512 + dv0 + j) * 512 + 8 * kg; const bf16* yp = KT + (bh * 256 + dk0 + j) * 256 + 8 * kg;
            if (J < 64) {
                bf16x8 x[8], y0[8], y1[8];
#pragma unroll
                for (int ks = 0; ks < 8; ++ks) { x[ks] = *(const bf16x8*)(xp + ks * 32); y0[ks] = *(const bf16x8*)(yp + ks * 32); y1[ks] = *(const bf16x8*)(yp + 16 * 256 + ks * 32); }
#pragma unroll
                for (int ks = 0; ks < 8; ++ks) { acc[0] = __builtin_amdgcn_mfma_f32_16x16x32_bf16(x[ks], y0[ks], acc[0], 0, 0, 0); acc[1] = __builtin_amdgcn_mfma_f32_16x16x32_bf16(x[ks], y1[ks], acc[1], 0, 0, 0); }
                acc[0] = acc[0] * g256; acc[1] = acc[1] * g256;
                if (J == 63) {
#pragma unroll
                    for (int nt = 0; nt < 2; ++nt)
#pragma unroll
                        for (int e = 0; e < 4; ++e) osp[((size_t)h * 256 + dk0 + 16 * nt + j) * 512 + dv0 + 4 * kg + e] = acc[nt][e]; }
            } else {
                (void)nks;
#pragma unroll
                for (int ks = 0; ks < 2; ++ks) { const bf16x8 x = *(const bf16x8*)(xp + ks * 32), y0 = *(const bf16x8*)(yp + ks * 32), y1 = *(const bf16x8*)(yp + 16 * 256 + ks * 32);
                    acc[0] = __builtin_amdgcn_mfma_f32_16x16x32_bf16(x, y0, acc[0], 0, 0, 0); acc[1] = __builtin_amdgcn_mfma_f32_16x16x32_bf16(x, y1, acc[1], 0, 0, 0); }
                float* so = oss + ((size_t)(J - 64) * 8 + h) * 256 * 512;
#pragma unroll
                for (int nt = 0; nt < 2; ++nt)
#pragma unroll
                    for (int e = 0; e < 4; ++e) so[(size_t)(dk0 + 16 * nt + j) * 512 + dv0 + 4 * kg + e] = acc[nt][e] * g64;
            }
        }
    }
}
__device__ __forceinline__ void ret_zero_pad(Frame& F, bf16* VS) {
    const size_t gt = (size_t)F.bid * NTHR + F.tid, NG = (size_t)F.G * NTHR, n = (size_t)NB * 8 * 512 * 24;
    for (size_t i = gt; i < n; i += NG) { const size_t rowi = i / 24, c = i % 24; *(v4u*)(VS + ((size_t)64 * 8 * 512 + rowi) * 512 + 64 + c * 8) = (v4u){0u, 0u, 0u, 0u}; }
}
__device__ __forceinline__ void ret_table(Frame& F, float* tab) {
    const size_t gt = (size_t)F.bid * NTHR + F.tid, NG = (size_t)F.G * NTHR;
    for (size_t e = gt; e < (size_t)MP * 128; e += NG) { float c, s; rope_cs((int)(e >> 7), (int)(e & 127), 128, c, s); tab[2 * e] = c; tab[2 * e + 1] = s; }
}
__device__ __forceinline__ void r_out(Frame& F, bf16* O, const bf16* RG) {
    const int gw = F.bid * NWAVES + F.wave, NGW = F.G * NWAVES, lane = F.lane;
    for (int it = gw; it < MT * 8; it += NGW) {
        const int row = it >> 3, h = it & 7; const size_t off = (size_t)row * 4096 + h * 512 + lane * 8;
        const v4u o4 = *(const v4u*)(O + off), g4 = *(const v4u*)(RG + off);
        float o[8] = {bflo(o4.x), bfhi(o4.x), bflo(o4.y), bfhi(o4.y), bflo(o4.z), bfhi(o4.z), bflo(o4.w), bfhi(o4.w)};
        const float g[8] = {bflo(g4.x), bfhi(g4.x), bflo(g4.y), bfhi(g4.y), bflo(g4.z), bfhi(g4.z), bflo(g4.w), bfhi(g4.w)};
        float ss = 0.f;
#pragma unroll
        for (int k = 0; k < 8; ++k) ss += o[k] * o[k];
        const float rstd = 1.f / sqrtf(wave_sum(ss) * (1.f / 512.f) + EPS);
#pragma unroll
        for (int k = 0; k < 8; ++k) o[k] = o[k] * rstd * silu_f(g[k]);
        v4u w; w.x = pk2(o[0], o[1]); w.y = pk2(o[2], o[3]); w.z = pk2(o[4], o[5]); w.w = pk2(o[6], o[7]);
        *(v4u*)(O + off) = w;
    }
}
struct EpiCIn {
    static constexpr int BMODE = 0;
    pg8::bf16_t* GU; pg8::bf16_t* GVT; pg8::bf16_t* SG; pg8::bf16_t* GVS; float* SSQ;
    __device__ __forceinline__ void operator()(const pg8::f32x4 (&acc)[2][2][4][2], const pg8::Unit& u, int wr, int wc, int fr, int fq) const {
        asm volatile("" : "+v"(fr), "+v"(fq));
        const int pn = u.pn, pm = u.pm, typ = pn >> 4, pt = pn & 15;
#pragma unroll
        for (int ai = 0; ai < 2; ++ai)
#pragma unroll
            for (int m = 0; m < 4; ++m) {
                const int i = ai * 128 + wr * 64 + m * 16 + fr; const size_t row = (size_t)pm * 256 + i; float ss = 0.f;
#pragma unroll
                for (int bj = 0; bj < 2; ++bj)
#pragma unroll
                    for (int n = 0; n < 2; ++n) { const int c = pt * 256 + bj * 128 + wc * 32 + n * 16 + 4 * fq; const pg8::f32x4 x = acc[ai][bj][m][n]; float y[4];
                        if (typ == 2) {
#pragma unroll
                            for (int e = 0; e < 4; ++e) y[e] = silu_f(x[e]);
                            v2u w; w.x = pk2(y[0], y[1]); w.y = pk2(y[2], y[3]); *(v2u*)(SG + row * 4096 + c) = w;
                        } else {
#pragma unroll
                            for (int e = 0; e < 4; ++e) y[e] = gelu_tanh_f(x[e]);
                            v2u w; w.x = pk2(y[0], y[1]); w.y = pk2(y[2], y[3]);
                            if (typ == 0) *(v2u*)(GU + row * 4096 + c) = w;
                            else { ss += (y[0] * y[0] + y[1] * y[1]) + (y[2] * y[2] + y[3] * y[3]);
                                pg8::bf16_t* t = GVT + ((size_t)pm * 4096 + c) * 256 + i;
                                t[0] = (pg8::bf16_t)(w.x & 0xffffu); t[256] = (pg8::bf16_t)(w.x >> 16); t[512] = (pg8::bf16_t)(w.y & 0xffffu); t[768] = (pg8::bf16_t)(w.y >> 16);
                                if (pm >= 64) *(v2u*)(GVS + (row - MP) * 4096 + c) = w; } } }
                if (typ == 1) { ss += __shfl_xor(ss, 16); ss += __shfl_xor(ss, 32); if (fq == 0) SSQ[row * 64 + pt * 4 + wc] = ss; }
                if (m & 1) asm volatile("" ::: "memory");
            }
    }
};
__device__ __forceinline__ void c_prep(Frame& F, const float* SSQ, const float* wsin, const float* vgain, const bf16* GVS, bf16* Wm, float* ovm) {
    LAS float* rs = (LAS float*)(F.lds + RING_OFF);
    const int tid = F.tid;
    for (int it = F.bid; it < 66 * 8; it += F.G) {
        const int J = it >> 3, g = it & 7; const int cl = J < 64 ? 128 : 64;
        __syncthreads();
        if (tid < 256) { const float* p = SSQ + ((size_t)J * 256 + tid) * 64; float s = 0.f;
#pragma unroll
            for (int k = 0; k < 16; ++k) { const f32x4 x = *(const f32x4*)(p + 4 * k); s += (x.x + x.y) + (x.z + x.w); }
            rs[tid] = 1.f / sqrtf(s * (1.f / 4096.f) + EPS); }
        __syncthreads();
        bf16* wm = Wm + (size_t)(J * 8 + g) * 65536;
        for (int e8 = tid; e8 < 8192; e8 += NTHR) { const int i = e8 >> 5, j0 = (e8 & 31) * 8; float y[8];
#pragma unroll
            for (int k = 0; k < 8; ++k) { const int j = j0 + k; const bool on = (i / cl == j / cl) && (j % cl <= i % cl);
                y[k] = on ? wsin[((size_t)g * 128 + (i % cl)) * 128 + (j % cl)] * rs[j] : 0.f; }
            v4u w; w.x = pk2(y[0], y[1]); w.y = pk2(y[2], y[3]); w.z = pk2(y[4], y[5]); w.w = pk2(y[6], y[7]);
            *(v4u*)(wm + i * 256 + j0) = w; }
    }
    const int gw = F.bid * NWAVES + F.wave, NGW = F.G * NWAVES, lane = F.lane;
    for (int r = gw; r < MS; r += NGW) {
        const float rstd = 1.f / sqrtf(wave_sum(SSQ[((size_t)MP + r) * 64 + lane]) * (1.f / 4096.f) + EPS);
#pragma unroll
        for (int k = 0; k < 8; ++k) { const int col = k * 512 + lane * 8; const v4u v4 = *(const v4u*)(GVS + (size_t)r * 4096 + col);
            const f32x4 ga = *(const f32x4*)(vgain + col), gb = *(const f32x4*)(vgain + col + 4);
            float* o = ovm + (size_t)r * 4096 + col;
            *(f32x4*)o = (f32x4){bflo(v4.x) * rstd * ga.x, bfhi(v4.x) * rstd * ga.y, bflo(v4.y) * rstd * ga.z, bfhi(v4.y) * rstd * ga.w};
            *(f32x4*)(o + 4) = (f32x4){bflo(v4.z) * rstd * gb.x, bfhi(v4.z) * rstd * gb.y, bflo(v4.w) * rstd * gb.z, bfhi(v4.w) * rstd * gb.w}; }
    }
}
struct CMixOrder {
    int G, c; const char* Wm; const char* GVT;
    __device__ __forceinline__ bool next(int i, pg8::Unit& u) const { const int L = i * G + c; if (L >= 66 * 16) return false; const int J = L >> 4, nt = L & 15;
        u.pm = J; u.pn = nt; u.a = Wm + ((size_t)(J * 8 + (nt >> 1)) * 65536) * 2; u.b = GVT + (((size_t)J * 4096 + nt * 256) * 256) * 2; return true; }
    __device__ __forceinline__ void a_ready(const pg8::Unit&) const {}
    __device__ __forceinline__ void done(const pg8::Unit&) const {}
};
struct EpiCMix {
    static constexpr int BMODE = 1;
    pg8::bf16_t* GU; const pg8::bf16_t* SG; const float* vgain; const float* bs;
    __device__ __forceinline__ void operator()(const pg8::f32x4 (&acc)[2][2][4][2], const pg8::Unit& u, int wr, int wc, int fr, int fq) const {
        asm volatile("" : "+v"(fr), "+v"(fq));
        const int J = u.pm, nt = u.pn, g = nt >> 1, cm = J < 64 ? 127 : 63;
#pragma unroll
        for (int bj = 0; bj < 2; ++bj) { const int c0 = nt * 256 + bj * 128 + wc * 32 + 8 * fq; const f32x4 ga = *(const f32x4*)(vgain + c0), gb = *(const f32x4*)(vgain + c0 + 4);
            const float gn[8] = {ga.x, ga.y, ga.z, ga.w, gb.x, gb.y, gb.z, gb.w};
#pragma unroll
            for (int ai = 0; ai < 2; ++ai)
#pragma unroll
                for (int m = 0; m < 4; ++m) { const int i = ai * 128 + wr * 64 + m * 16 + fr; const size_t off = ((size_t)J * 256 + i) * 4096 + c0; const float b = bs[g * 128 + (i & cm)];
                    const v4u u4 = *(const v4u*)(GU + off), s4 = *(const v4u*)(SG + off); const pg8::f32x4 v0 = acc[ai][bj][m][0], v1 = acc[ai][bj][m][1];
                    const float mx[8] = {v0[0], v0[1], v0[2], v0[3], v1[0], v1[1], v1[2], v1[3]};
                    const float uu[8] = {bflo(u4.x), bfhi(u4.x), bflo(u4.y), bfhi(u4.y), bflo(u4.z), bfhi(u4.z), bflo(u4.w), bfhi(u4.w)};
                    const float sg[8] = {bflo(s4.x), bfhi(s4.x), bflo(s4.y), bfhi(s4.y), bflo(s4.z), bfhi(s4.z), bflo(s4.w), bfhi(s4.w)}; float y[8];
#pragma unroll
                    for (int k = 0; k < 8; ++k) y[k] = uu[k] * (mx[k] * gn[k] + b) * sg[k];
                    v4u w; w.x = pk2(y[0], y[1]); w.y = pk2(y[2], y[3]); w.z = pk2(y[4], y[5]); w.w = pk2(y[6], y[7]);
                    *(v4u*)(GU + off) = w; } }
    }
};
__device__ __forceinline__ float diff_lambda(const float* q1, const float* k1, const float* q2, const float* k2, float lam_init) {
    float a = 0.f, b = 0.f;
    for (int i = 0; i < 64; ++i) { a += q1[i] * k1[i]; b += q2[i] * k2[i]; }
    return expf(a) - expf(b) + lam_init;
}

constexpr int N_PHASES = 21;
__global__ void __launch_bounds__(NTHR, 2) mega(Args args) {
    extern __shared__ __attribute__((aligned(16))) unsigned char lds[];
    Frame F;
    F.lds = (LAS unsigned char*)lds; F.tid = threadIdx.x; F.lane = F.tid & 63; F.wave = __builtin_amdgcn_readfirstlane(F.tid >> 6); F.G = gridDim.x; F.bid = blockIdx.x;
    F.in = args.in; F.out = args.out; F.ws = args.ws;
    unsigned char* ws = args.ws; float* out = args.out;
    bf16* W_AIN[2] = {(bf16*)(ws + WS_WAIN0), (bf16*)(ws + WS_WAIN1)}; bf16* W_AOUT[2] = {(bf16*)(ws + WS_WAOUT0), (bf16*)(ws + WS_WAOUT1)};
    bf16* W_RIN = (bf16*)(ws + WS_WRIN); bf16* W_ROUT = (bf16*)(ws + WS_WROUT); bf16* W_CIN = (bf16*)(ws + WS_WCIN); bf16* W_COUT = (bf16*)(ws + WS_WCOUT);
    bf16* XN = (bf16*)(ws + WS_XN); bf16* Z = (bf16*)(ws + WS_Z);
    bf16* Qs = (bf16*)(ws + WS_QS); bf16* KP = (bf16*)(ws + WS_KP); bf16* VP = (bf16*)(ws + WS_VP); bf16* KC = (bf16*)(ws + WS_KC); bf16* VC = (bf16*)(ws + WS_VC); bf16* AO_A = (bf16*)(ws + WS_AOA);
    bf16* KT = (bf16*)(ws + WS_KT); bf16* RG = (bf16*)(ws + WS_RG); bf16* QP = (bf16*)(ws + WS_QP); bf16* KN = (bf16*)(ws + WS_KN); bf16* VS = (bf16*)(ws + WS_VS); bf16* ORET = (bf16*)(ws + WS_ORET);
    bf16* GU = (bf16*)(ws + WS_GU); bf16* SG = (bf16*)(ws + WS_SG); bf16* GVT = (bf16*)(ws + WS_GVT); bf16* WM = (bf16*)(ws + WS_WM); float* SSQ = (float*)(ws + WS_SSQ); bf16* GVS = (bf16*)(ws + WS_GVS); float* TABR = (float*)(ws + WS_TABR); float* TABA = (float*)(ws + WS_TABA); bf16* GA = (bf16*)(ws + WS_GA);
    const int lo = args.ph_lo, hi = args.ph_hi;
    volatile LAS unsigned* MISC = (volatile LAS unsigned*)(F.lds + MISC_OFF);
    for (int u = F.tid; u < (LDS_BYTES - MISC_OFF) / 4; u += NTHR) ((LAS unsigned*)(F.lds + MISC_OFF))[u] = 0u;
    __syncthreads();
    XcdBarrier bar = xcd_barrier_post((unsigned*)(ws + WS_CTL) + 4096, MISC + 8);
#define IN(k) (lo <= (k) && (k) < hi)
#define PH_ENTER() do { int t_ = threadIdx.x; asm volatile("" : "+v"(t_)); F.tid = t_; F.lane = t_ & 63; } while (0)
    volatile LAS int* DRW = (volatile LAS int*)(F.lds + MISC_OFF + 64);
    unsigned* DCTR = (unsigned*)(ws + WS_CTL) + 8192;
#define DRAIN(ph, total, BODY) do { for (;;) { __syncthreads(); if (F.tid == 0) DRW[0] = (int)atomicAdd(DCTR + 64 * (ph), 1u); __syncthreads(); const int c_ = DRW[0]; if (c_ >= (total)) break; BODY } } while (0)
#define SEAM(k) do { if (IN(k) && IN((k) + 1)) xcd_barrier(bar); } while (0)

#define GEMM_STORE(Aptr, Wptr, NN, KK, Optr) do { pg8::GemmP g{KK, KK, (KK) / 64}; pg8::StaticOrder S; S.init(MT / 256, (NN) / 256, F.G, F.bid, Aptr, Wptr, KK, KK); pg8::EpiStoreBf16 E{(pg8::bf16_t*)(Optr), NN}; \
        pg8::gemm_phase<pg8::EpiStoreBf16, pg8::StaticOrder>(F.lds + RING_OFF, g, S, E); } while (0)
#define GEMM_RESID(Aptr, Wptr, KK, BP, BS) do { pg8::GemmP g{KK, KK, (KK) / 64}; pg8::StaticOrder S; S.init(MT / 256, DM / 256, F.G, F.bid, Aptr, Wptr, KK, KK); pg8::EpiResid E{BP, BS, out, MP}; \
        pg8::gemm_phase<pg8::EpiResid, pg8::StaticOrder>(F.lds + RING_OFF, g, S, E); } while (0)

    PH_ENTER(); if (IN(0)) {
        transpose_weight(F, args.in[I_AWIN], 2048, 8192, W_AIN[0]); attn_table(F, TABA);
        norm_rows(F, args.in[I_XP], args.in[I_XS], args.in[I_NW], XN);
    }
    SEAM(0);
#define GEMM_AIN(Wptr, J_) do { pg8::GemmP g{2048, 2048, 32}; pg8::StaticOrder S; S.init(MT / 256, 32, F.G, F.bid, XN, Wptr, 2048, 2048); \
        EpiAIn E{Qs, KP, VP, KC, VC, GA, out + O_KP + (size_t)(J_) * MP * DM, out + O_VP + (size_t)(J_) * MP * DM, out + O_KS + (size_t)(J_) * MS * DM, out + O_VS + (size_t)(J_) * MS * DM, TABA, args.in[I_AQG] + 64 * (J_), args.in[I_AKG] + 64 * (J_)}; \
        pg8::gemm_phase<EpiAIn, pg8::StaticOrder>(F.lds + RING_OFF, g, S, E); } while (0)
    PH_ENTER(); if (IN(1)) { GEMM_AIN(W_AIN[0], 0);
        const int n0 = CC_CHUNKS, n1 = n0 + tw_chunks(2048, 2048), n2 = n1 + TR_CHUNKS;
        DRAIN(1, n2, if (c_ < n0) cc_run(F, args.in[I_CK], args.in[I_CV], KC, VC, c_); else if (c_ < n1) tw_run(F, args.in[I_AWOUT], 2048, 2048, W_AOUT[0], c_ - n0); else tr_run(F, TABR, c_ - n1);); }
    SEAM(1);
    PH_ENTER(); if (IN(3)) { const float li = 0.8f - 0.6f * expf(-0.3f * 0.f); const float lam = diff_lambda(args.in[I_LQ1], args.in[I_LK1], args.in[I_LQ2], args.in[I_LK2], li);
        attn_fast(F, Qs, KP, VP, KC, VC, GA, AO_A, lam, 1.f - li, args.in[I_ASG]); }
    SEAM(3);
    PH_ENTER(); if (IN(4)) { GEMM_RESID(AO_A, W_AOUT[0], 2048, args.in[I_XP], args.in[I_XS]);
        const int n0 = tw_chunks(2048, 12288), n1 = n0 + tw_chunks(4096, 2048);
        DRAIN(4, n1, if (c_ < n0) tw_run(F, args.in[I_RWIN], 2048, 12288, W_RIN, c_); else tw_run(F, args.in[I_RWOUT], 4096, 2048, W_ROUT, c_ - n0);); }
    SEAM(4);
    PH_ENTER(); if (IN(5)) { norm_rows(F, out + O_YP, out + O_YS, args.in[I_NW] + DM, XN); ret_zero_pad(F, VS); }
    SEAM(5);
    PH_ENTER(); if (IN(6)) { pg8::GemmP g{2048, 2048, 32}; pg8::StaticOrder S; S.init(MT / 256, 48, F.G, F.bid, XN, W_RIN, 2048, 2048); EpiRet E{QP, KN, KT, VS, RG, TABR};
        pg8::gemm_phase<EpiRet, pg8::StaticOrder>(F.lds + RING_OFF, g, S, E); }
    SEAM(6);
    PH_ENTER(); if (IN(7)) { { pg8::GemmP g{4096, 2048, 4}; RetQKOrder S{F.G, F.bid, (const char*)QP, (const char*)KN}; EpiRetQK E{QP}; pg8::gemm_phase<EpiRetQK, RetQKOrder>(F.lds + RING_OFF, g, S, E); }
        ret_scan(F, KT, VS, args.in[I_SR], out + O_SP, out + O_SS); }
    SEAM(7);
    PH_ENTER(); if (IN(8)) { pg8::GemmP g{4096, 512, 8}; RetOOrder S{F.G, F.bid, (const char*)QP, (const char*)VS}; EpiRetO E{ORET}; pg8::gemm_phase<EpiRetO, RetOOrder>(F.lds + RING_OFF, g, S, E); }
    SEAM(8);
    PH_ENTER(); if (IN(9)) r_out(F, ORET, RG);
    SEAM(9);
    PH_ENTER(); if (IN(10)) { GEMM_RESID(ORET, W_ROUT, 4096, out + O_YP, out + O_YS);
        const int n0 = tw_chunks(2048, 12288), n1 = n0 + tw_chunks(4096, 2048), n2 = n1 + tw_chunks(2048, 8192), n3 = n2 + tw_chunks(2048, 2048);
        DRAIN(10, n3, if (c_ < n0) tw_run(F, args.in[I_CWIN], 2048, 12288, W_CIN, c_); else if (c_ < n1) tw_run(F, args.in[I_CWOUT], 4096, 2048, W_COUT, c_ - n0);
                      else if (c_ < n2) tw_run(F, args.in[I_AWIN] + (size_t)2048 * 8192, 2048, 8192, W_AIN[1], c_ - n1); else tw_run(F, args.in[I_AWOUT] + (size_t)2048 * 2048, 2048, 2048, W_AOUT[1], c_ - n2);); }
    SEAM(10);
    PH_ENTER(); if (IN(11)) norm_rows(F, out + O_YP, out + O_YS, args.in[I_NW] + 2 * DM, XN);
    SEAM(11);
    PH_ENTER(); if (IN(12)) { pg8::GemmP g{2048, 2048, 32}; pg8::StaticOrder S; S.init(MT / 256, 48, F.G, F.bid, XN, W_CIN, 2048, 2048); EpiCIn E{GU, GVT, SG, GVS, SSQ};
        pg8::gemm_phase<EpiCIn, pg8::StaticOrder>(F.lds + RING_OFF, g, S, E); }
    SEAM(12);
    PH_ENTER(); if (IN(13)) c_prep(F, SSQ, args.in[I_CWS], args.in[I_CVG], GVS, WM, out + O_VM);
    SEAM(13);
    PH_ENTER(); if (IN(14)) { pg8::GemmP g{256, 256, 4}; CMixOrder S{F.G, F.bid, (const char*)WM, (const char*)GVT}; EpiCMix E{GU, SG, args.in[I_CVG], args.in[I_CBS]}; pg8::gemm_phase<EpiCMix, CMixOrder>(F.lds + RING_OFF, g, S, E); }
    SEAM(14);
    PH_ENTER(); if (IN(15)) { GEMM_RESID(GU, W_COUT, 4096, out + O_YP, out + O_YS);
        DRAIN(15, CC_CHUNKS, cc_run(F, args.in[I_CK] + (size_t)NB * PAST * DM, args.in[I_CV] + (size_t)NB * PAST * DM, KC, VC, c_);); }
    SEAM(15);
    PH_ENTER(); if (IN(16)) norm_rows(F, out + O_YP, out + O_YS, args.in[I_NW] + 3 * DM, XN);
    SEAM(16);
    PH_ENTER(); if (IN(17)) GEMM_AIN(W_AIN[1], 1);
    SEAM(17);
    PH_ENTER(); if (IN(19)) { const float li = 0.8f - 0.6f * expf(-0.3f * 3.f); const float lam = diff_lambda(args.in[I_LQ1] + 64, args.in[I_LK1] + 64, args.in[I_LQ2] + 64, args.in[I_LK2] + 64, li);
        attn_fast(F, Qs, KP, VP, KC, VC, GA, AO_A, lam, 1.f - li, args.in[I_ASG] + 128); }
    SEAM(19);
    PH_ENTER(); if (IN(20)) GEMM_RESID(AO_A, W_AOUT[1], 2048, out + O_YP, out + O_YS);
#undef IN
#undef SEAM
}

extern "C" void kernel_launch(void* const* d_in, const int* in_sizes, int n_in, void* d_out, int out_size, void* d_ws, size_t ws_size, hipStream_t stream) {
    static int grid = 0;
    if (grid == 0) {
        if (n_in != N_IN || (size_t)out_size != O_END || ws_size < WS_END) { fprintf(stderr, "kernel_launch: unexpected shapes: n_in %d out %d ws %zu (need %zu)\n", n_in, out_size, ws_size, (size_t)WS_END); grid = -1; return; }
        int dev = 0, cus = 0;
        if (hipGetDevice(&dev) != hipSuccess || hipDeviceGetAttribute(&cus, hipDeviceAttributeMultiprocessorCount, dev) != hipSuccess) { grid = -1; return; }
        if (hipFuncSetAttribute((const void*)mega, hipFuncAttributeMaxDynamicSharedMemorySize, LDS_BYTES) != hipSuccess) { fprintf(stderr, "kernel_launch: hipFuncSetAttribute failed\n"); grid = -1; return; }
        (void)hipGetLastError();
        grid = cus;
    }
    if (grid < 0) return;
    Args a{};
    for (int i = 0; i < N_IN; ++i) a.in[i] = (const float*)d_in[i];
    a.out = (float*)d_out; a.ws = (unsigned char*)d_ws;
    (void)hipMemsetAsync((char*)d_ws + WS_CTL, 0, CTL_ZERO_BYTES, stream);
    a.ph_lo = 0; a.ph_hi = N_PHASES;
    hipLaunchKernelGGL(mega, dim3(grid), dim3(NTHR), LDS_BYTES, stream, a);
}
```

Baseline: 9.201 ms.

## Compute retention chunk KV outer products with tiled GEMM, then scan elementwise

```diff
diff --git a/kernel.hip b/kernel.hip
--- a/kernel.hip
+++ b/kernel.hip
@@ -2,6 +2,7 @@
 #include <cstdio>
 #include <cstdint>
 
+__device__ __forceinline__ int lane_now() { int l; asm volatile("v_mbcnt_lo_u32_b32 %0, -1, 0\n\tv_mbcnt_hi_u32_b32 %0, -1, %0" : "=v"(l)); return l; }
 namespace pg8 {
 #define PG8_LAS __attribute__((address_space(3)))
 typedef unsigned short bf16_t;
@@ -66,8 +67,8 @@
 };
 
 template <class Epi, class Sched, bool ALIGN_EPI = true>
-__device__ __forceinline__ void gemm_phase(PG8_LAS unsigned char* lds, const GemmP g, const Sched& S, const Epi& E) {
-    int tid = threadIdx.x; asm volatile("" : "+v"(tid));
+__device__ __forceinline__ void gemm_phase(PG8_LAS unsigned char* lds, const GemmP g, const Sched& S, const Epi& E, int tid) {
+    asm volatile("" : "+v"(tid));
     const int wid = __builtin_amdgcn_readfirstlane(tid >> 6), lane = tid & 63, wr = wid >> 2, wc = wid & 3, fr = lane & 15, fq = lane >> 4;
     const int nt = g.nt;
     unsigned voffA[2], voffB[2];
@@ -176,6 +177,7 @@
 constexpr size_t WS_KT = 112 * MiB, WS_RG = 282 * MiB, WS_QP = 414 * MiB, WS_KN = 546 * MiB, WS_VS = 612 * MiB, WS_ORET = 900 * MiB;
 constexpr size_t WS_GU = 282 * MiB, WS_SG = 414 * MiB, WS_GVT = 546 * MiB, WS_WM = 678 * MiB, WS_SSQ = 744 * MiB, WS_GVS = 752 * MiB;
 constexpr size_t WS_GA = 282 * MiB;
+constexpr size_t WS_KVX = 184 * MiB;
 constexpr size_t WS_TABR = 1040 * MiB, WS_TABA = 1056 * MiB, WS_END = 1060 * MiB;
 
 #define GAS __attribute__((address_space(1)))
@@ -239,10 +241,10 @@
     }
     nloc = mine > 0u ? mine : 1u; nx = cnt > 0u ? cnt : 1u;
 }
-__device__ __forceinline__ void xcd_barrier(const XcdBarrier& b) {
+__device__ __forceinline__ void xcd_barrier(const XcdBarrier& b, bool leader) {
     asm volatile("s_waitcnt vmcnt(0)" ::: "memory");
     __syncthreads();
-    if (threadIdx.x == 0) {
+    if (leader) {
         unsigned* bar = b.bar;
         __builtin_amdgcn_s_waitcnt(0);
         unsigned nloc = b.st[0], nx = b.st[1];
@@ -345,7 +347,7 @@
     static constexpr int BMODE = 2;
     pg8::bf16_t *Qs, *KP, *VP, *KC, *VC, *GA; float *okp, *ovp, *oks, *ovs; const float* tab; const float* qg; const float* kg;
     __device__ __forceinline__ void operator()(const pg8::f32x4 (&acc)[2][2][4][2], const pg8::Unit& u, int wr, int wc, int fr, int fq) const {
-        asm volatile("" : "+v"(fr), "+v"(fq));
+        { const int l_ = lane_now(); fr = l_ & 15; fq = l_ >> 4; }
         const int pn = u.pn, pm = u.pm, typ = pn >> 3, cl = ((pn & 7) * 4 + wc) * 64 + 8 * fq;
         float g1[8], g2[8];
         if (typ < 2) { const float* gp = (typ == 0 ? qg : kg) + 8 * fq; const pg8::f32x4 a = *(const pg8::f32x4*)gp, b = *(const pg8::f32x4*)(gp + 4), c = *(const pg8::f32x4*)(gp + 32), d = *(const pg8::f32x4*)(gp + 36);
@@ -428,7 +430,7 @@
 #define DA_FOFF(f) ((((f) & 3) * 4096) + (((f) >> 2) * 1024))
 #pragma unroll
     for (int a = 0; a < 8; ++a) {
-        if constexpr (PV) { if (a >= 4) { vlo[a - 4] = vtr(vp + DA_FOFF(a - 4)); vhi[a - 4] = vtr(vp + DA_FOFF(a - 4) + 512); DA_SBAR(); } }
+        if constexpr (PV) { if (a >= 4) { if (VAR != 4) { vlo[a - 4] = vtr(vp + DA_FOFF(a - 4)); vhi[a - 4] = vtr(vp + DA_FOFF(a - 4) + 512); } else { vlo[a - 4] = s16x4{1, 2, 3, 4}; vhi[a - 4] = s16x4{5, 6, 7, 8}; } DA_SBAR(); } }
         if constexpr (QK) {
             if (a & 1) C1 = (a < 2) ? DA_MFMA(kf[a], qr[a >> 1], f32x16{}) : DA_MFMA(kf[a], qr[a >> 1], C1);
             else       C0 = (a < 2) ? DA_MFMA(kf[a], qr[a >> 1], f32x16{}) : DA_MFMA(kf[a], qr[a >> 1], C0);
@@ -442,7 +444,7 @@
         if constexpr (PV) {
             const bf16x8 vf = (bf16x8){vlo[p & 3][0], vlo[p & 3][1], vlo[p & 3][2], vlo[p & 3][3], vhi[p & 3][0], vhi[p & 3][1], vhi[p & 3][2], vhi[p & 3][3]};
             if (VAR != 3) o[p & 3] = DA_MFMA(__builtin_bit_cast(bf16x8, pw[p >> 2]), vf, o[p & 3]); else { o[p & 3][0] += __builtin_bit_cast(float, (int)vf[0] | ((int)vf[4] << 16)); }
-            if (p < 12) { vlo[p & 3] = vtr(vp + DA_FOFF(p + 4)); vhi[p & 3] = vtr(vp + DA_FOFF(p + 4) + 512); }
+            if (p < 12 && VAR != 4) { vlo[p & 3] = vtr(vp + DA_FOFF(p + 4)); vhi[p & 3] = vtr(vp + DA_FOFF(p + 4) + 512); }
         }
         if constexpr (QK) {
             float e0, e1;
@@ -451,7 +453,7 @@
             else       { e0 = __builtin_amdgcn_exp2f(C1[2 * p - 16]); e1 = __builtin_amdgcn_exp2f(C1[2 * p - 15]); }
             s0 += e0; s1 += e1; pwn[p >> 2][p & 3] = cvtpk_s(e0, e1);
             DA_PIN(s0); DA_PIN(s1); DA_PIN(pwn[p >> 2]);
-            if (p >= 8) { const int j = p - 8; kf[j] = *(const __attribute__((address_space(3))) bf16x8*)(kpn + (j >> 1) * 2048 + (j & 1) * 512); }
+            if (p >= 8 && VAR != 6) { const int j = p - 8; kf[j] = *(const __attribute__((address_space(3))) bf16x8*)(kpn + (j >> 1) * 2048 + (j & 1) * 512); }
         }
         DA_SBAR();
     }
@@ -460,8 +462,8 @@
 }
 
 template <int VAR>
-__device__ __forceinline__ void attn_unit(const Unit& u, char* shm, float lam, float one_m_li, const float* sub_gain) {
-    int tid = threadIdx.x; asm volatile("" : "+v"(tid));
+__device__ __forceinline__ void attn_unit(const Unit& u, char* shm, float lam, float one_m_li, const float* sub_gain, int tid) {
+    asm volatile("" : "+v"(tid));
     const int lane = tid & 63, r32 = lane & 31, hi = lane >> 5; const int wid = __builtin_amdgcn_readfirstlane(tid >> 6), s = wid >> 2, g = wid & 3;
     const int NT = u.NT; const int wt = u.full ? (g < 2 ? NT - 1 : NT) : (g < 2 ? NT : 0);
     const unsigned lds0 = (unsigned)(uintptr_t)shm;
@@ -490,15 +492,19 @@
 #pragma unroll
     for (int j = 0; j < 8; ++j) kf[j] = *(const __attribute__((address_space(3))) bf16x8*)(kp0 + (j >> 1) * 2048 + (j & 1) * 512);
     int ks_cur = 0  , vs_prev = 2  ;
-    for (int t = 0; t <= NT; ++t) {
-        DA_WAIT_BAR(4);
-        const int ks_next = (ks_cur == 2) ? 0 : ks_cur + 1, vs_cur = (vs_prev == 2) ? 0 : vs_prev + 1, vs_next = (vs_cur == 2) ? 0 : vs_cur + 1;
-        DA_DMA_K(t + 3, ks_cur); DA_DMA_V(t + 1, vs_next);
-        const lds_cptr kpn = kp0 + ks_next * KSLOT; const lds_cptr vp = vp0 + vs_prev * VSLOT;
-        if (t < wt) { if (t > 0) step<true, true, VAR>(kpn, vp, qr, kf, o, pw, l_reg); else step<true, false, VAR>(kpn, vp, qr, kf, o, pw, l_reg); }
-        else if (t == wt && t > 0) step<false, true, VAR>(kpn, vp, qr, kf, o, pw, l_reg);
-        ks_cur = ks_next; vs_prev = vs_cur;
-    }
+#define DA_TOP(t) \
+        DA_WAIT_BAR(4);                                          \
+        const int ks_next = (ks_cur == 2) ? 0 : ks_cur + 1, vs_cur = (vs_prev == 2) ? 0 : vs_prev + 1, vs_next = (vs_cur == 2) ? 0 : vs_cur + 1; \
+        if (VAR != 7) { DA_DMA_K((t) + 3, ks_cur); DA_DMA_V((t) + 1, vs_next); }       \
+        const lds_cptr kpn = kp0 + ks_next * KSLOT; const lds_cptr vp = vp0 + vs_prev * VSLOT; (void)kpn; (void)vp
+#define DA_ROT() do { ks_cur = ks_next; vs_prev = vs_cur; } while (0)
+    int t = 0;
+    { DA_TOP(0); if (wt > 0) step<true, false, VAR>(kpn, vp, qr, kf, o, pw, l_reg); DA_ROT(); t = 1; }
+    for (; t < wt; ++t) { DA_TOP(t); step<true, true, VAR>(kpn, vp, qr, kf, o, pw, l_reg); DA_ROT(); }
+    if (wt > 0) { DA_TOP(t); step<false, true, VAR>(kpn, vp, qr, kf, o, pw, l_reg); DA_ROT(); ++t; }
+    for (; t <= NT; ++t) { DA_TOP(t); DA_ROT(); }
+#undef DA_TOP
+#undef DA_ROT
     { auto rr = __builtin_amdgcn_permlane32_swap(__float_as_uint(l_reg), __float_as_uint(l_reg), false, false); l_reg = __uint_as_float(rr[0]) + __uint_as_float(rr[1]); }
     if (hi == 0) wsf[r32] = l_reg;
     DA_WAIT_BAR(0);
@@ -565,7 +571,7 @@
             u.Q = Qs + row0 * DM + h * 128; u.K = KP + h * 128; u.V = VP + h * 128; u.G = GA + row0 * DM + h * 128; u.AO = AO + row0 * DM + h * 128; u.NT = 2 * qb + 2; u.full = 1; }
         else { const long row0 = MP + 64L * b;
             u.Q = Qs + row0 * DM + h * 128; u.K = KC + (long)b * KCROWS * DM + h * 128; u.V = VC + (long)b * KCROWS * DM + h * 128; u.G = GA + row0 * DM + h * 128; u.AO = AO + row0 * DM + h * 128; u.NT = KCROWS / 64; u.full = 0; }
-        dattn::attn_unit<VAR>(u, (char*)F.lds + RING_OFF, lam, one_m_li, sub_gain);
+        dattn::attn_unit<VAR>(u, (char*)F.lds + RING_OFF, lam, one_m_li, sub_gain, F.tid);
     }
 }
 constexpr int RBLK = 72;
@@ -574,7 +580,7 @@
     static constexpr int BMODE = 0;
     pg8::bf16_t* QP; pg8::bf16_t* KN; pg8::bf16_t* KT; pg8::bf16_t* VS; pg8::bf16_t* RG; const float* tab;
     __device__ __forceinline__ void operator()(const pg8::f32x4 (&acc)[2][2][4][2], const pg8::Unit& u, int wr, int wc, int fr, int fq) const {
-        asm volatile("" : "+v"(fr), "+v"(fq));
+        { const int l_ = lane_now(); fr = l_ & 15; fq = l_ >> 4; }
         const int pn = u.pn, pm = u.pm;
 #pragma unroll
         for (int ai = 0; ai < 2; ++ai)
@@ -627,7 +633,7 @@
     static constexpr int BMODE = 1;
     pg8::bf16_t* QP;
     __device__ __forceinline__ void operator()(const pg8::f32x4 (&acc)[2][2][4][2], const pg8::Unit& u, int wr, int wc, int fr, int fq) const {
-        asm volatile("" : "+v"(fr), "+v"(fq));
+        { const int l_ = lane_now(); fr = l_ & 15; fq = l_ >> 4; }
         const int J = u.pm, h = u.pn, nv = J < 64 ? 256 : 64; const size_t r0 = ret_row0(J);
 #pragma unroll
         for (int ai = 0; ai < 2; ++ai)
@@ -653,7 +659,7 @@
     static constexpr int BMODE = 1;
     pg8::bf16_t* O;
     __device__ __forceinline__ void operator()(const pg8::f32x4 (&acc)[2][2][4][2], const pg8::Unit& u, int wr, int wc, int fr, int fq) const {
-        asm volatile("" : "+v"(fr), "+v"(fq));
+        { const int l_ = lane_now(); fr = l_ & 15; fq = l_ >> 4; }
         const int J = u.pm, h = u.pn >> 1, half = u.pn & 1, nv = J < 64 ? 256 : 64; const size_t r0 = ret_row0(J); const float lg = ret_lg2(h);
 #pragma unroll
         for (int ai = 0; ai < 2; ++ai)
@@ -666,49 +672,67 @@
                         *(v4u*)(O + (r0 + i) * 4096 + h * 512 + half * 256 + j0) = w; } } }
     }
 };
-__device__ __forceinline__ void ret_scan(Frame& F, const bf16* KT, bf16* VS, const float* state_in, float* osp, float* oss) {
-    typedef short bf16x8 __attribute__((ext_vector_type(8)));
-    const int lane = F.lane, j = lane & 15, kg = lane >> 4, w = F.wave;
-    for (int it = F.bid; it < 256; it += F.G) {
-        const int h = it >> 5, dv0 = (it & 31) * 16, dk0 = w * 32; const float lg = ret_lg2(h), g256 = exp2f(256.f * lg), g64 = exp2f(64.f * lg);
-        f32x4 acc[2]; acc[0] = (f32x4){0.f, 0.f, 0.f, 0.f}; acc[1] = acc[0];
-        for (int J = 0; J < RBLK; ++J) {
-            const size_t bh = (size_t)(J * 8 + h);
-            if (J >= 64) { const float* si = state_in + ((size_t)(J - 64) * 8 + h) * 256 * 512;
-#pragma unroll
-                for (int nt = 0; nt < 2; ++nt)
-#pragma unroll
-                    for (int e = 0; e < 4; ++e) acc[nt][e] = si[(size_t)(dk0 + 16 * nt + j) * 512 + dv0 + 4 * kg + e]; }
-#pragma unroll
-            for (int nt = 0; nt < 2; ++nt)
-#pragma unroll
-                for (int e = 0; e < 4; ++e) VS[(bh * 512 + dv0 + 4 * kg + e) * 512 + 256 + dk0 + 16 * nt + j] = (bf16)f2bf(acc[nt][e]);
-            const int nks = J < 64 ? 8 : 2;
-            const bf16* xp = VS + (bh * 512 + dv0 + j) * 512 + 8 * kg; const bf16* yp = KT + (bh * 256 + dk0 + j) * 256 + 8 * kg;
-            if (J < 64) {
-                bf16x8 x[8], y0[8], y1[8];
-#pragma unroll
-                for (int ks = 0; ks < 8; ++ks) { x[ks] = *(const bf16x8*)(xp + ks * 32); y0[ks] = *(const bf16x8*)(yp + ks * 32); y1[ks] = *(const bf16x8*)(yp + 16 * 256 + ks * 32); }
-#pragma unroll
-                for (int ks = 0; ks < 8; ++ks) { acc[0] = __builtin_amdgcn_mfma_f32_16x16x32_bf16(x[ks], y0[ks], acc[0], 0, 0, 0); acc[1] = __builtin_amdgcn_mfma_f32_16x16x32_bf16(x[ks], y1[ks], acc[1], 0, 0, 0); }
-                acc[0] = acc[0] * g256; acc[1] = acc[1] * g256;
-                if (J == 63) {
-#pragma unroll
-                    for (int nt = 0; nt < 2; ++nt)
-#pragma unroll
-                        for (int e = 0; e < 4; ++e) osp[((size_t)h * 256 + dk0 + 16 * nt + j) * 512 + dv0 + 4 * kg + e] = acc[nt][e]; }
-            } else {
-                (void)nks;
-#pragma unroll
-                for (int ks = 0; ks < 2; ++ks) { const bf16x8 x = *(const bf16x8*)(xp + ks * 32), y0 = *(const bf16x8*)(yp + ks * 32), y1 = *(const bf16x8*)(yp + 16 * 256 + ks * 32);
-                    acc[0] = __builtin_amdgcn_mfma_f32_16x16x32_bf16(x, y0, acc[0], 0, 0, 0); acc[1] = __builtin_amdgcn_mfma_f32_16x16x32_bf16(x, y1, acc[1], 0, 0, 0); }
-                float* so = oss + ((size_t)(J - 64) * 8 + h) * 256 * 512;
-#pragma unroll
-                for (int nt = 0; nt < 2; ++nt)
-#pragma unroll
-                    for (int e = 0; e < 4; ++e) so[(size_t)(dk0 + 16 * nt + j) * 512 + dv0 + 4 * kg + e] = acc[nt][e] * g64;
-            }
+struct RetKVOrder {
+    int G, c; const char* VS; const char* KT;
+    __device__ __forceinline__ bool next(int i, pg8::Unit& u) const { const int L = i * G + c; if (L >= RBLK * 16) return false; const int J = L >> 4, r = L & 15, h = r >> 1, half = r & 1;
+        u.pm = J; u.pn = r; u.a = VS + (((size_t)(J * 8 + h) * 512 + half * 256) * 512) * 2; u.b = KT + ((size_t)(J * 8 + h) * 256 * 256) * 2; return true; }
+    __device__ __forceinline__ void a_ready(const pg8::Unit&) const {}
+    __device__ __forceinline__ void done(const pg8::Unit&) const {}
+};
+struct EpiRetKV {
+    static constexpr int BMODE = 1;
+    pg8::bf16_t* VS; pg8::bf16_t* KVX;
+    __device__ __forceinline__ void operator()(const pg8::f32x4 (&acc)[2][2][4][2], const pg8::Unit& u, int wr, int wc, int fr, int fq) const {
+        { const int l_ = lane_now(); fr = l_ & 15; fq = l_ >> 4; }
+        const int J = u.pm, h = u.pn >> 1, half = u.pn & 1;
+        pg8::bf16_t* base; int pitch;
+        if (J < 63) { base = VS + ((size_t)((J + 1) * 8 + h) * 512 + half * 256) * 512 + 256; pitch = 512; }
+        else { base = KVX + ((size_t)((J - 63) * 8 + h) * 512 + half * 256) * 256; pitch = 256; }
+#pragma unroll
+        for (int ai = 0; ai < 2; ++ai)
+#pragma unroll
+            for (int m = 0; m < 4; ++m) { pg8::bf16_t* rowp = base + (size_t)(ai * 128 + wr * 64 + m * 16 + fr) * pitch + wc * 32 + 8 * fq;
+#pragma unroll
+                for (int bj = 0; bj < 2; ++bj) { const pg8::f32x4 v0 = acc[ai][bj][m][0], v1 = acc[ai][bj][m][1];
+                    v4u w; w.x = pk2(v0[0], v0[1]); w.y = pk2(v0[2], v0[3]); w.z = pk2(v1[0], v1[1]); w.w = pk2(v1[2], v1[3]);
+                    *(v4u*)(rowp + bj * 128) = w; } }
+    }
+};
+__device__ __forceinline__ void ret_scan(Frame& F, bf16* VS, const bf16* KVX, const float* state_in, float* osp, float* oss) {
+    const int gt = F.bid * NTHR + F.tid;
+    for (int c = gt; c < 8 * 512 * 32; c += F.G * NTHR) {
+        const int h = c >> 14, dv = (c >> 5) & 511, dk0 = (c & 31) * 8; const float lg = ret_lg2(h), g256 = exp2f(256.f * lg), g64 = exp2f(64.f * lg);
+        float S[8];
+#pragma unroll
+        for (int k = 0; k < 8; ++k) S[k] = 0.f;
+        bf16* slot = VS + ((size_t)h * 512 + dv) * 512 + 256 + dk0;
+        *(v4u*)slot = (v4u){0u, 0u, 0u, 0u};
+        v4u nx = *(const v4u*)(slot + (size_t)8 * 512 * 512);
+        for (int J = 1; J < 64; ++J) {
+            const v4u kv = nx; bf16* sj = slot + (size_t)J * 8 * 512 * 512;
+            if (J < 63) nx = *(const v4u*)(sj + (size_t)8 * 512 * 512);
+            const float x[8] = {bflo(kv.x), bfhi(kv.x), bflo(kv.y), bfhi(kv.y), bflo(kv.z), bfhi(kv.z), bflo(kv.w), bfhi(kv.w)};
+#pragma unroll
+            for (int k = 0; k < 8; ++k) S[k] = (S[k] + x[k]) * g256;
+            v4u w; w.x = pk2(S[0], S[1]); w.y = pk2(S[2], S[3]); w.z = pk2(S[4], S[5]); w.w = pk2(S[6], S[7]);
+            *(v4u*)sj = w;
         }
+        { const v4u kv = *(const v4u*)(KVX + ((size_t)h * 512 + dv) * 256 + dk0);
+          const float x[8] = {bflo(kv.x), bfhi(kv.x), bflo(kv.y), bfhi(kv.y), bflo(kv.z), bfhi(kv.z), bflo(kv.w), bfhi(kv.w)};
+#pragma unroll
+          for (int k = 0; k < 8; ++k) osp[((size_t)h * 256 + dk0 + k) * 512 + dv] = (S[k] + x[k]) * g256; }
+    }
+    for (int c = gt; c < NB * 8 * 512 * 32; c += F.G * NTHR) {
+        const int dv = c & 511, dk0 = ((c >> 9) & 31) * 8, h = (c >> 14) & 7, b = c >> 17; const float g64 = exp2f(64.f * ret_lg2(h));
+        const float* si = state_in + (((size_t)b * 8 + h) * 256 + dk0) * 512 + dv; float* so = oss + (((size_t)b * 8 + h) * 256 + dk0) * 512 + dv;
+        const v4u kv = *(const v4u*)(KVX + ((size_t)((1 + b) * 8 + h) * 512 + dv) * 256 + dk0);
+        const float x[8] = {bflo(kv.x), bfhi(kv.x), bflo(kv.y), bfhi(kv.y), bflo(kv.z), bfhi(kv.z), bflo(kv.w), bfhi(kv.w)}; float s0[8];
+#pragma unroll
+        for (int k = 0; k < 8; ++k) s0[k] = si[(size_t)k * 512];
+        v4u w; w.x = pk2(s0[0], s0[1]); w.y = pk2(s0[2], s0[3]); w.z = pk2(s0[4], s0[5]); w.w = pk2(s0[6], s0[7]);
+        *(v4u*)(VS + ((size_t)((64 + b) * 8 + h) * 512 + dv) * 512 + 256 + dk0) = w;
+#pragma unroll
+        for (int k = 0; k < 8; ++k) so[(size_t)k * 512] = (s0[k] + x[k]) * g64;
     }
 }
 __device__ __forceinline__ void ret_zero_pad(Frame& F, bf16* VS) {
@@ -740,7 +764,7 @@
     static constexpr int BMODE = 0;
     pg8::bf16_t* GU; pg8::bf16_t* GVT; pg8::bf16_t* SG; pg8::bf16_t* GVS; float* SSQ;
     __device__ __forceinline__ void operator()(const pg8::f32x4 (&acc)[2][2][4][2], const pg8::Unit& u, int wr, int wc, int fr, int fq) const {
-        asm volatile("" : "+v"(fr), "+v"(fq));
+        { const int l_ = lane_now(); fr = l_ & 15; fq = l_ >> 4; }
         const int pn = u.pn, pm = u.pm, typ = pn >> 4, pt = pn & 15;
 #pragma unroll
         for (int ai = 0; ai < 2; ++ai)
@@ -810,7 +834,7 @@
     static constexpr int BMODE = 1;
     pg8::bf16_t* GU; const pg8::bf16_t* SG; const float* vgain; const float* bs;
     __device__ __forceinline__ void operator()(const pg8::f32x4 (&acc)[2][2][4][2], const pg8::Unit& u, int wr, int wc, int fr, int fq) const {
-        asm volatile("" : "+v"(fr), "+v"(fq));
+        { const int l_ = lane_now(); fr = l_ & 15; fq = l_ >> 4; }
         const int J = u.pm, nt = u.pn, g = nt >> 1, cm = J < 64 ? 127 : 63;
 #pragma unroll
         for (int bj = 0; bj < 2; ++bj) { const int c0 = nt * 256 + bj * 128 + wc * 32 + 8 * fq; const f32x4 ga = *(const f32x4*)(vgain + c0), gb = *(const f32x4*)(vgain + c0 + 4);
@@ -847,23 +871,23 @@
     bf16* XN = (bf16*)(ws + WS_XN); bf16* Z = (bf16*)(ws + WS_Z);
     bf16* Qs = (bf16*)(ws + WS_QS); bf16* KP = (bf16*)(ws + WS_KP); bf16* VP = (bf16*)(ws + WS_VP); bf16* KC = (bf16*)(ws + WS_KC); bf16* VC = (bf16*)(ws + WS_VC); bf16* AO_A = (bf16*)(ws + WS_AOA);
     bf16* KT = (bf16*)(ws + WS_KT); bf16* RG = (bf16*)(ws + WS_RG); bf16* QP = (bf16*)(ws + WS_QP); bf16* KN = (bf16*)(ws + WS_KN); bf16* VS = (bf16*)(ws + WS_VS); bf16* ORET = (bf16*)(ws + WS_ORET);
-    bf16* GU = (bf16*)(ws + WS_GU); bf16* SG = (bf16*)(ws + WS_SG); bf16* GVT = (bf16*)(ws + WS_GVT); bf16* WM = (bf16*)(ws + WS_WM); float* SSQ = (float*)(ws + WS_SSQ); bf16* GVS = (bf16*)(ws + WS_GVS); float* TABR = (float*)(ws + WS_TABR); float* TABA = (float*)(ws + WS_TABA); bf16* GA = (bf16*)(ws + WS_GA);
+    bf16* GU = (bf16*)(ws + WS_GU); bf16* SG = (bf16*)(ws + WS_SG); bf16* GVT = (bf16*)(ws + WS_GVT); bf16* WM = (bf16*)(ws + WS_WM); float* SSQ = (float*)(ws + WS_SSQ); bf16* GVS = (bf16*)(ws + WS_GVS); float* TABR = (float*)(ws + WS_TABR); bf16* KVX = (bf16*)(ws + WS_KVX); float* TABA = (float*)(ws + WS_TABA); bf16* GA = (bf16*)(ws + WS_GA);
     const int lo = args.ph_lo, hi = args.ph_hi;
     volatile LAS unsigned* MISC = (volatile LAS unsigned*)(F.lds + MISC_OFF);
     for (int u = F.tid; u < (LDS_BYTES - MISC_OFF) / 4; u += NTHR) ((LAS unsigned*)(F.lds + MISC_OFF))[u] = 0u;
     __syncthreads();
     XcdBarrier bar = xcd_barrier_post((unsigned*)(ws + WS_CTL) + 4096, MISC + 8);
 #define IN(k) (lo <= (k) && (k) < hi)
-#define PH_ENTER() do { int t_ = threadIdx.x; asm volatile("" : "+v"(t_)); F.tid = t_; F.lane = t_ & 63; } while (0)
+#define PH_ENTER() do { int t_ = F.wave * 64 + lane_now(); F.tid = t_; F.lane = t_ & 63; } while (0)
     volatile LAS int* DRW = (volatile LAS int*)(F.lds + MISC_OFF + 64);
     unsigned* DCTR = (unsigned*)(ws + WS_CTL) + 8192;
-#define DRAIN(ph, total, BODY) do { for (;;) { __syncthreads(); if (F.tid == 0) DRW[0] = (int)atomicAdd(DCTR + 64 * (ph), 1u); __syncthreads(); const int c_ = DRW[0]; if (c_ >= (total)) break; BODY } } while (0)
-#define SEAM(k) do { if (IN(k) && IN((k) + 1)) xcd_barrier(bar); } while (0)
+#define DRAIN(ph, total, BODY) do { PH_ENTER(); for (;;) { __syncthreads(); if (F.tid == 0) DRW[0] = (int)atomicAdd(DCTR + 64 * (ph), 1u); __syncthreads(); const int c_ = DRW[0]; if (c_ >= (total)) break; BODY } } while (0)
+#define SEAM(k) do { if (IN(k) && IN((k) + 1)) xcd_barrier(bar, F.wave == 0 && lane_now() == 0); } while (0)
 
 #define GEMM_STORE(Aptr, Wptr, NN, KK, Optr) do { pg8::GemmP g{KK, KK, (KK) / 64}; pg8::StaticOrder S; S.init(MT / 256, (NN) / 256, F.G, F.bid, Aptr, Wptr, KK, KK); pg8::EpiStoreBf16 E{(pg8::bf16_t*)(Optr), NN}; \
-        pg8::gemm_phase<pg8::EpiStoreBf16, pg8::StaticOrder>(F.lds + RING_OFF, g, S, E); } while (0)
+        pg8::gemm_phase<pg8::EpiStoreBf16, pg8::StaticOrder>(F.lds + RING_OFF, g, S, E, F.tid); } while (0)
 #define GEMM_RESID(Aptr, Wptr, KK, BP, BS) do { pg8::GemmP g{KK, KK, (KK) / 64}; pg8::StaticOrder S; S.init(MT / 256, DM / 256, F.G, F.bid, Aptr, Wptr, KK, KK); pg8::EpiResid E{BP, BS, out, MP}; \
-        pg8::gemm_phase<pg8::EpiResid, pg8::StaticOrder>(F.lds + RING_OFF, g, S, E); } while (0)
+        pg8::gemm_phase<pg8::EpiResid, pg8::StaticOrder>(F.lds + RING_OFF, g, S, E, F.tid); } while (0)
 
     PH_ENTER(); if (IN(0)) {
         transpose_weight(F, args.in[I_AWIN], 2048, 8192, W_AIN[0]); attn_table(F, TABA);
@@ -872,7 +896,7 @@
     SEAM(0);
 #define GEMM_AIN(Wptr, J_) do { pg8::GemmP g{2048, 2048, 32}; pg8::StaticOrder S; S.init(MT / 256, 32, F.G, F.bid, XN, Wptr, 2048, 2048); \
         EpiAIn E{Qs, KP, VP, KC, VC, GA, out + O_KP + (size_t)(J_) * MP * DM, out + O_VP + (size_t)(J_) * MP * DM, out + O_KS + (size_t)(J_) * MS * DM, out + O_VS + (size_t)(J_) * MS * DM, TABA, args.in[I_AQG] + 64 * (J_), args.in[I_AKG] + 64 * (J_)}; \
-        pg8::gemm_phase<EpiAIn, pg8::StaticOrder>(F.lds + RING_OFF, g, S, E); } while (0)
+        pg8::gemm_phase<EpiAIn, pg8::StaticOrder>(F.lds + RING_OFF, g, S, E, F.tid); } while (0)
     PH_ENTER(); if (IN(1)) { GEMM_AIN(W_AIN[0], 0);
         const int n0 = CC_CHUNKS, n1 = n0 + tw_chunks(2048, 2048), n2 = n1 + TR_CHUNKS;
         DRAIN(1, n2, if (c_ < n0) cc_run(F, args.in[I_CK], args.in[I_CV], KC, VC, c_); else if (c_ < n1) tw_run(F, args.in[I_AWOUT], 2048, 2048, W_AOUT[0], c_ - n0); else tr_run(F, TABR, c_ - n1);); }
@@ -887,12 +911,14 @@
     PH_ENTER(); if (IN(5)) { norm_rows(F, out + O_YP, out + O_YS, args.in[I_NW] + DM, XN); ret_zero_pad(F, VS); }
     SEAM(5);
     PH_ENTER(); if (IN(6)) { pg8::GemmP g{2048, 2048, 32}; pg8::StaticOrder S; S.init(MT / 256, 48, F.G, F.bid, XN, W_RIN, 2048, 2048); EpiRet E{QP, KN, KT, VS, RG, TABR};
-        pg8::gemm_phase<EpiRet, pg8::StaticOrder>(F.lds + RING_OFF, g, S, E); }
+        pg8::gemm_phase<EpiRet, pg8::StaticOrder>(F.lds + RING_OFF, g, S, E, F.tid); }
     SEAM(6);
-    PH_ENTER(); if (IN(7)) { { pg8::GemmP g{4096, 2048, 4}; RetQKOrder S{F.G, F.bid, (const char*)QP, (const char*)KN}; EpiRetQK E{QP}; pg8::gemm_phase<EpiRetQK, RetQKOrder>(F.lds + RING_OFF, g, S, E); }
-        ret_scan(F, KT, VS, args.in[I_SR], out + O_SP, out + O_SS); }
+    PH_ENTER(); if (IN(7)) { { pg8::GemmP g{4096, 2048, 4}; RetQKOrder S{F.G, F.bid, (const char*)QP, (const char*)KN}; EpiRetQK E{QP}; pg8::gemm_phase<EpiRetQK, RetQKOrder>(F.lds + RING_OFF, g, S, E, F.tid); }
+        PH_ENTER(); { pg8::GemmP g{512, 256, 4}; RetKVOrder S{F.G, F.bid, (const char*)VS, (const char*)KT}; EpiRetKV E{VS, KVX}; pg8::gemm_phase<EpiRetKV, RetKVOrder>(F.lds + RING_OFF, g, S, E, F.tid); }
+        xcd_barrier(bar, F.wave == 0 && lane_now() == 0);
+        PH_ENTER(); ret_scan(F, VS, KVX, args.in[I_SR], out + O_SP, out + O_SS); }
     SEAM(7);
-    PH_ENTER(); if (IN(8)) { pg8::GemmP g{4096, 512, 8}; RetOOrder S{F.G, F.bid, (const char*)QP, (const char*)VS}; EpiRetO E{ORET}; pg8::gemm_phase<EpiRetO, RetOOrder>(F.lds + RING_OFF, g, S, E); }
+    PH_ENTER(); if (IN(8)) { pg8::GemmP g{4096, 512, 8}; RetOOrder S{F.G, F.bid, (const char*)QP, (const char*)VS}; EpiRetO E{ORET}; pg8::gemm_phase<EpiRetO, RetOOrder>(F.lds + RING_OFF, g, S, E, F.tid); }
     SEAM(8);
     PH_ENTER(); if (IN(9)) r_out(F, ORET, RG);
     SEAM(9);
@@ -904,11 +930,11 @@
     PH_ENTER(); if (IN(11)) norm_rows(F, out + O_YP, out + O_YS, args.in[I_NW] + 2 * DM, XN);
     SEAM(11);
     PH_ENTER(); if (IN(12)) { pg8::GemmP g{2048, 2048, 32}; pg8::StaticOrder S; S.init(MT / 256, 48, F.G, F.bid, XN, W_CIN, 2048, 2048); EpiCIn E{GU, GVT, SG, GVS, SSQ};
-        pg8::gemm_phase<EpiCIn, pg8::StaticOrder>(F.lds + RING_OFF, g, S, E); }
+        pg8::gemm_phase<EpiCIn, pg8::StaticOrder>(F.lds + RING_OFF, g, S, E, F.tid); }
     SEAM(12);
     PH_ENTER(); if (IN(13)) c_prep(F, SSQ, args.in[I_CWS], args.in[I_CVG], GVS, WM, out + O_VM);
     SEAM(13);
-    PH_ENTER(); if (IN(14)) { pg8::GemmP g{256, 256, 4}; CMixOrder S{F.G, F.bid, (const char*)WM, (const char*)GVT}; EpiCMix E{GU, SG, args.in[I_CVG], args.in[I_CBS]}; pg8::gemm_phase<EpiCMix, CMixOrder>(F.lds + RING_OFF, g, S, E); }
+    PH_ENTER(); if (IN(14)) { pg8::GemmP g{256, 256, 4}; CMixOrder S{F.G, F.bid, (const char*)WM, (const char*)GVT}; EpiCMix E{GU, SG, args.in[I_CVG], args.in[I_CBS]}; pg8::gemm_phase<EpiCMix, CMixOrder>(F.lds + RING_OFF, g, S, E, F.tid); }
     SEAM(14);
     PH_ENTER(); if (IN(15)) { GEMM_RESID(GU, W_COUT, 4096, out + O_YP, out + O_YS);
         DRAIN(15, CC_CHUNKS, cc_run(F, args.in[I_CK] + (size_t)NB * PAST * DM, args.in[I_CV] + (size_t)NB * PAST * DM, KC, VC, c_);); }
```

After: 8.848 ms. 1.04x faster.
